# Optimization experiments

Hardware: AMD Instinct MI355X
Metric: run time of the kernel (lower is better)

The kernel has to match this reference:

```python
"""One layer of a hybrid autoregressive decoder trunk (Griffin-style parallel gated merge).

Inputs: x (BATCH, SEQ, D_MODEL) float32 plus per-layer parameters (leading DEPTH axis) and one
shared T5 relative-position bias table. Output: (BATCH, SEQ, D_MODEL).

Layer:  h = RMSNorm(x)
        [u | q | k_cmp v_cmp k_slc v_slc k_win v_win | nsa gates | branch gates] = h @ W_in
        y_a = Up_a( GLU( S5(u) ) ),   y_b = Up_b( NSA(q, k/v per branch, gates, T5 bias) )
        x  += ( sigmoid(g_a) * y_a + sigmoid(g_b) * y_b ) @ W_out
        x  += SwiGLU(RMSNorm(x))
Final RMSNorm.
"""
import math
import jax, jax.numpy as jnp
from jax import lax
import numpy as np

D_MODEL = 1024
BATCH = 1
SEQ = 16384
DEPTH = 1

EPS = 1e-6
SSM_WIDTH = 512
SSM_GROUP = 16
SSM_GROUPS = SSM_WIDTH // SSM_GROUP
SSM_STATE = 64
DT_MIN = 1e-3
DT_MAX = 1e-1
NSA_HEADS = 8
NSA_KV_HEADS = 2
GQA_RATIO = NSA_HEADS // NSA_KV_HEADS
HEAD_DIM = 64
NSA_WIDTH = NSA_HEADS * HEAD_DIM
KV_WIDTH = NSA_KV_HEADS * HEAD_DIM
CMP_LEN = 32
CMP_STRIDE = 16
CMP_HIDDEN = 256
SLC_LEN = 64
N_SEL = 16
N_LOCAL = 2
WINDOW = 512
Q_BLOCK = 128
BIG = 1e4
REL_BUCKETS = 32
REL_MAX_DIST = 128
D_FF = -(-8 * D_MODEL // (3 * 256)) * 256

IN_SIZES = [SSM_WIDTH, NSA_WIDTH] + [KV_WIDTH] * 6 + [3 * NSA_HEADS, 2 * D_MODEL]
IN_COLS = sum(IN_SIZES)
IN_SPLITS = [int(v) for v in np.cumsum(IN_SIZES)[:-1]]


def rmsnorm(x, g):
    x32 = x.astype(jnp.float32)
    y = x32 * lax.rsqrt(jnp.mean(x32 * x32, axis=-1, keepdims=True) + EPS)
    return (y * g.astype(jnp.float32)).astype(x.dtype)


def masked_softmax(logits, mask):
    l = jnp.where(mask, logits.astype(jnp.float32), -1e30)
    m = jnp.max(l, axis=-1, keepdims=True)
    p = jnp.exp(l - m) * mask
    return p / jnp.maximum(jnp.sum(p, axis=-1, keepdims=True), 1e-30)


def t5_bucket(dist):
    n = jnp.maximum(dist, 0)
    max_exact = REL_BUCKETS // 2
    nf = jnp.maximum(n, 1).astype(jnp.float32)
    large = max_exact + (jnp.log(nf / max_exact) / math.log(REL_MAX_DIST / max_exact)
                         * (REL_BUCKETS - max_exact)).astype(jnp.int32)
    large = jnp.minimum(large, REL_BUCKETS - 1)
    return jnp.where(n < max_exact, n, large)


def head_bias(rel_bias, dist):
    b = rel_bias.astype(jnp.float32)[t5_bucket(dist)]
    b = b.reshape(dist.shape + (NSA_KV_HEADS, GQA_RATIO))
    return jnp.transpose(b, (2, 3, 0, 1))


def s5_mixer(u, a_re, a_im, log_dt, b_re, b_im, c_re, c_im, d, w_glu):
    bsz, s, _ = u.shape
    f32 = jnp.float32
    lam = lax.complex(a_re.astype(f32), a_im.astype(f32))
    dt = jnp.exp(log_dt.astype(f32))[:, None]
    lam_bar = jnp.exp(lam * dt)
    b = lax.complex(b_re.astype(f32), b_im.astype(f32))
    b_bar = ((lam_bar - 1.0) / lam)[..., None] * b
    c = lax.complex(c_re.astype(f32), c_im.astype(f32))
    ug = u.astype(f32).reshape(bsz, s, SSM_GROUPS, SSM_GROUP)
    bu = jnp.einsum("bsgc,gpc->bsgp", ug.astype(jnp.complex64), b_bar)
    a = jnp.broadcast_to(lam_bar, bu.shape)

    def combine(e1, e2):
        a1, x1 = e1
        a2, x2 = e2
        return a1 * a2, a2 * x1 + x2

    _, states = lax.associative_scan(combine, (a, bu), axis=1)
    y = jnp.einsum("bsgp,gcp->bsgc", states, c).real \
        + d.astype(f32).reshape(SSM_GROUPS, SSM_GROUP) * ug
    y = y.reshape(bsz, s, SSM_WIDTH).astype(u.dtype)
    z = jax.nn.gelu(y)
    return z * jax.nn.sigmoid(z @ w_glu)


def compress(k, pos, w1, w2):
    bsz, s = k.shape[0], k.shape[1]
    n_cmp = (s - CMP_LEN) // CMP_STRIDE + 1
    idx = np.arange(n_cmp)[:, None] * CMP_STRIDE + np.arange(CMP_LEN)[None, :]
    blocks = k[:, idx] + pos[None, None, :, None, :]
    blocks = jnp.transpose(blocks, (0, 1, 3, 2, 4)).reshape(bsz, n_cmp, NSA_KV_HEADS, CMP_LEN * HEAD_DIM)
    return jax.nn.gelu(blocks @ w1) @ w2


def nsa_mixer(q, kc, vc, ks, vs, kw, vw, gates, rel_bias):
    bsz, s = q.shape[0], q.shape[1]
    n_cmp = kc.shape[1]
    n_slc = s // SLC_LEN
    n_sel = min(N_SEL, n_slc)
    n_qblk = s // Q_BLOCK
    cmp_end = jnp.asarray(np.arange(n_cmp) * CMP_STRIDE + CMP_LEN - 1, dtype=jnp.int32)
    ratio = SLC_LEN // CMP_STRIDE
    front = CMP_LEN // CMP_STRIDE - 1
    w_ov = [float(v) for v in np.convolve(np.ones(ratio), np.ones(CMP_LEN // CMP_STRIDE))]
    back = ratio * n_slc + len(w_ov) - 1 - front - n_cmp
    ks_t = jnp.transpose(ks.reshape(bsz, n_slc, SLC_LEN, NSA_KV_HEADS, HEAD_DIM), (0, 3, 1, 2, 4))
    vs_t = jnp.transpose(vs.reshape(bsz, n_slc, SLC_LEN, NSA_KV_HEADS, HEAD_DIM), (0, 3, 1, 2, 4))
    pad_w = ((0, 0), (WINDOW, 0), (0, 0), (0, 0))
    kw_pad = jnp.pad(kw, pad_w)
    vw_pad = jnp.pad(vw, pad_w)
    tab_t = rel_bias.astype(jnp.float32).T.reshape(NSA_KV_HEADS, GQA_RATIO, REL_BUCKETS)
    bi = jnp.arange(bsz).reshape(bsz, 1, 1, 1)
    gi = jnp.arange(NSA_KV_HEADS).reshape(1, NSA_KV_HEADS, 1, 1)
    gi6 = jnp.arange(NSA_KV_HEADS).reshape(1, NSA_KV_HEADS, 1, 1, 1, 1)
    ri6 = jnp.arange(GQA_RATIO).reshape(1, 1, GQA_RATIO, 1, 1, 1)
    blk = jnp.arange(n_slc)

    def block(i):
        s0 = i * Q_BLOCK
        t = s0 + jnp.arange(Q_BLOCK)
        qb = lax.dynamic_slice_in_dim(q, s0, Q_BLOCK, axis=1)
        gb = lax.dynamic_slice_in_dim(gates, s0, Q_BLOCK, axis=1)
        dist_c = t[:, None] - cmp_end[None, :]
        logit_c = jnp.einsum("bqgrd,bngd->bgrqn", qb, kc) + head_bias(rel_bias, dist_c)
        p_c = masked_softmax(logit_c, dist_c >= 0)
        o_c = jnp.einsum("bgrqn,bngd->bqgrd", p_c.astype(vc.dtype), vc)
        imp = jnp.pad(p_c.sum(axis=2), ((0, 0), (0, 0), (0, 0), (front, back)))
        p_slc = sum(w_ov[o] * imp[..., o:o + ratio * n_slc:ratio] for o in range(len(w_ov)))
        cur = t // SLC_LEN
        valid = blk[None, :] <= cur[:, None]
        forced = valid & ((blk[None, :] == 0) | (blk[None, :] >= cur[:, None] - (N_LOCAL - 1)))
        score = jnp.where(forced, BIG, jnp.where(valid, p_slc, -BIG))
        _, sel = lax.top_k(score, n_sel)
        ks_g = ks_t[bi, gi, sel]
        vs_g = vs_t[bi, gi, sel]
        pos_s = sel[..., None] * SLC_LEN + jnp.arange(SLC_LEN)
        dist_s = t[None, None, :, None, None] - pos_s
        bias_s = tab_t[gi6, ri6, t5_bucket(dist_s)[:, :, None]]
        logit_s = jnp.einsum("bqgrd,bgqksd->bgrqks", qb, ks_g) + bias_s
        kflat = n_sel * SLC_LEN
        p_s = masked_softmax(logit_s.reshape(bsz, NSA_KV_HEADS, GQA_RATIO, Q_BLOCK, kflat),
                             (dist_s >= 0).reshape(bsz, NSA_KV_HEADS, 1, Q_BLOCK, kflat))
        o_s = jnp.einsum("bgrqk,bgqkd->bqgrd", p_s.astype(vs.dtype),
                         vs_g.reshape(bsz, NSA_KV_HEADS, Q_BLOCK, kflat, HEAD_DIM))
        kwb = lax.dynamic_slice_in_dim(kw_pad, s0, WINDOW + Q_BLOCK, axis=1)
        vwb = lax.dynamic_slice_in_dim(vw_pad, s0, WINDOW + Q_BLOCK, axis=1)
        pos_w = s0 - WINDOW + jnp.arange(WINDOW + Q_BLOCK)
        dist_w = t[:, None] - pos_w[None, :]
        mask_w = (dist_w >= 0) & (dist_w < WINDOW) & (pos_w[None, :] >= 0)
        logit_w = jnp.einsum("bqgrd,bkgd->bgrqk", qb, kwb) + head_bias(rel_bias, dist_w)
        p_w = masked_softmax(logit_w, mask_w)
        o_w = jnp.einsum("bgrqk,bkgd->bqgrd", p_w.astype(vw.dtype), vwb)
        o = gb[..., 0:1] * o_c + gb[..., 1:2] * o_s + gb[..., 2:3] * o_w
        return o.reshape(bsz, Q_BLOCK, NSA_WIDTH)

    out = lax.map(block, jnp.arange(n_qblk))
    return jnp.transpose(out, (1, 0, 2, 3)).reshape(bsz, s, NSA_WIDTH)


def setup_inputs(seed: int = 0) -> dict:
    key = jax.random.key(seed)
    ks = jax.random.split(key, 32)
    nrm = lambda k, shape, scale: jax.random.normal(k, shape, jnp.float32) * scale
    L = DEPTH
    n_idx = jnp.arange(SSM_STATE, dtype=jnp.float32)
    return {
        "x": nrm(ks[0], (BATCH, SEQ, D_MODEL), 1.0),
        "norm_mix_g": 1.0 + nrm(ks[1], (L, D_MODEL), 0.01),
        "w_in": nrm(ks[2], (L, D_MODEL, IN_COLS), D_MODEL ** -0.5),
        "ssm_a_re": -0.5 + nrm(ks[3], (L, SSM_GROUPS, SSM_STATE), 0.01),
        "ssm_a_im": math.pi * n_idx + nrm(ks[4], (L, SSM_GROUPS, SSM_STATE), 0.01),
        "ssm_log_dt": jax.random.uniform(ks[5], (L, SSM_GROUPS), jnp.float32,
                                         math.log(DT_MIN), math.log(DT_MAX)),
        "ssm_b_re": nrm(ks[6], (L, SSM_GROUPS, SSM_STATE, SSM_GROUP), (2 * SSM_GROUP) ** -0.5),
        "ssm_b_im": nrm(ks[7], (L, SSM_GROUPS, SSM_STATE, SSM_GROUP), (2 * SSM_GROUP) ** -0.5),
        "ssm_c_re": nrm(ks[8], (L, SSM_GROUPS, SSM_GROUP, SSM_STATE), SSM_STATE ** -0.5),
        "ssm_c_im": nrm(ks[9], (L, SSM_GROUPS, SSM_GROUP, SSM_STATE), SSM_STATE ** -0.5),
        "ssm_d": nrm(ks[10], (L, SSM_WIDTH), 1.0),
        "ssm_w_glu": nrm(ks[11], (L, SSM_WIDTH, SSM_WIDTH), SSM_WIDTH ** -0.5),
        "w_up_ssm": nrm(ks[12], (L, SSM_WIDTH, D_MODEL), SSM_WIDTH ** -0.5),
        "cmp_pos_k": nrm(ks[13], (L, CMP_LEN, HEAD_DIM), 0.1),
        "cmp_pos_v": nrm(ks[14], (L, CMP_LEN, HEAD_DIM), 0.1),
        "cmp_w1_k": nrm(ks[15], (L, CMP_LEN * HEAD_DIM, CMP_HIDDEN), (CMP_LEN * HEAD_DIM) ** -0.5),
        "cmp_w2_k": nrm(ks[16], (L, CMP_HIDDEN, HEAD_DIM), CMP_HIDDEN ** -0.5),
        "cmp_w1_v": nrm(ks[17], (L, CMP_LEN * HEAD_DIM, CMP_HIDDEN), (CMP_LEN * HEAD_DIM) ** -0.5),
        "cmp_w2_v": nrm(ks[18], (L, CMP_HIDDEN, HEAD_DIM), CMP_HIDDEN ** -0.5),
        "rel_bias": nrm(ks[19], (REL_BUCKETS, NSA_HEADS), 0.5),
        "w_up_nsa": nrm(ks[20], (L, NSA_WIDTH, D_MODEL), NSA_WIDTH ** -0.5),
        "w_out": nrm(ks[21], (L, D_MODEL, D_MODEL), D_MODEL ** -0.5),
        "norm_ffn_g": 1.0 + nrm(ks[22], (L, D_MODEL), 0.01),
        "w_ffn_gate": nrm(ks[23], (L, D_MODEL, D_FF), D_MODEL ** -0.5),
        "w_ffn_up": nrm(ks[24], (L, D_MODEL, D_FF), D_MODEL ** -0.5),
        "w_ffn_down": nrm(ks[25], (L, D_FF, D_MODEL), D_FF ** -0.5),
        "norm_final_g": 1.0 + nrm(ks[26], (D_MODEL,), 0.01),
    }


def reference(x, norm_mix_g, w_in, ssm_a_re, ssm_a_im, ssm_log_dt, ssm_b_re, ssm_b_im,
              ssm_c_re, ssm_c_im, ssm_d, ssm_w_glu, w_up_ssm, cmp_pos_k, cmp_pos_v,
              cmp_w1_k, cmp_w2_k, cmp_w1_v, cmp_w2_v, rel_bias, w_up_nsa, w_out,
              norm_ffn_g, w_ffn_gate, w_ffn_up, w_ffn_down, norm_final_g):
    bsz, s, _ = x.shape
    kv_shape = (bsz, s, NSA_KV_HEADS, HEAD_DIM)
    for l in range(DEPTH):
        h = rmsnorm(x, norm_mix_g[l])
        proj = h @ w_in[l]
        u, q, kc_r, vc_r, ks_r, vs_r, kw_r, vw_r, g_nsa, g_br = jnp.split(proj, IN_SPLITS, axis=-1)
        y_a = s5_mixer(u, ssm_a_re[l], ssm_a_im[l], ssm_log_dt[l], ssm_b_re[l], ssm_b_im[l],
                       ssm_c_re[l], ssm_c_im[l], ssm_d[l], ssm_w_glu[l]) @ w_up_ssm[l]
        qh = q.reshape(bsz, s, NSA_KV_HEADS, GQA_RATIO, HEAD_DIM) * (HEAD_DIM ** -0.5)
        kc = compress(kc_r.reshape(kv_shape), cmp_pos_k[l], cmp_w1_k[l], cmp_w2_k[l])
        vc = compress(vc_r.reshape(kv_shape), cmp_pos_v[l], cmp_w1_v[l], cmp_w2_v[l])
        gates = jax.nn.sigmoid(g_nsa).reshape(bsz, s, NSA_KV_HEADS, GQA_RATIO, 3)
        y_b = nsa_mixer(qh, kc, vc, ks_r.reshape(kv_shape), vs_r.reshape(kv_shape),
                        kw_r.reshape(kv_shape), vw_r.reshape(kv_shape), gates, rel_bias) @ w_up_nsa[l]
        g_a, g_b = jnp.split(jax.nn.sigmoid(g_br), 2, axis=-1)
        x = x + (g_a * y_a + g_b * y_b) @ w_out[l]
        h = rmsnorm(x, norm_ffn_g[l])
        x = x + (jax.nn.silu(h @ w_ffn_gate[l]) * (h @ w_ffn_up[l])) @ w_ffn_down[l]
    return rmsnorm(x, norm_final_g)
```

## Files before the change

kernel.hip:

```cpp
#include <hip/hip_runtime.h>
#include <hip/hip_cooperative_groups.h>
#include <cstdio>
#include <cstdint>
namespace cg = cooperative_groups;

#ifndef MK_N_LAUNCHES
#define MK_N_LAUNCHES 1
#endif

namespace pg8 {
#define PG8_LAS __attribute__((address_space(3)))
typedef unsigned short bf16_t;
typedef short bf16x8 __attribute__((ext_vector_type(8)));
typedef float f32x4 __attribute__((ext_vector_type(4)));
typedef unsigned u32x4 __attribute__((ext_vector_type(4)));
constexpr int BM = 256, BK = 64, HALF = 128, HTB = HALF * BK * 2, STAGE_BYTES = 8 * HTB, NXCD = 8, WGM = 8;

__host__ __device__ __forceinline__ int lds_byte(int r, int c) { const int st = (r >> 4) * 2 + (c >> 5), rr = r & 15, cc = c & 31, ob = rr * 64 + cc * 2; return st * 1024 + (ob ^ (((ob >> 9) & 1) << 5)); }
__host__ __device__ __forceinline__ void stage_rc(int b, int& R, int& C) { const int st = b / 1024, sb = b % 1024, swz = sb ^ (((sb >> 9) & 1) << 5); R = (st >> 1) * 16 + swz / 64; C = (st & 1) * 32 + (swz % 64) / 2; }
__host__ __device__ __forceinline__ int perm32(int rho) { const int n = rho >> 4, i = rho & 15; return 8 * (i >> 2) + 4 * n + (i & 3); }

struct Unit { int pm, pn, ks, seg; };
struct Gemm { const bf16_t* A; const bf16_t* Bt; int M, N, K, ld; const bf16_t* A2; const bf16_t* Bt2; };

struct StaticOrder {
    static constexpr bool SINGLE = false;
    int nM, nN, nwg, G, c;
    __host__ __device__ void init(int M, int N, int G_, int c_) { nM = M / BM; nN = N / BM; nwg = nM * nN; G = G_; c = c_; }
    __host__ __device__ bool next(int i, Unit& u) const {
        const long L = (long)i * G + c; if (L >= nwg) return false;
        int wgid = (int)L; { const int q = nwg / NXCD, r = nwg % NXCD, xcd = wgid % NXCD, off = wgid / NXCD; wgid = (xcd < r ? xcd * (q + 1) : r * (q + 1) + (xcd - r) * q) + off; }
        const int nig = WGM * nN, gid = wgid / nig, fm = gid * WGM, gsz = (nM - fm) < WGM ? (nM - fm) : WGM;
        u.pm = fm + ((wgid % nig) % gsz); u.pn = (wgid % nig) / gsz; u.ks = 0; u.seg = 0; return true;
    }
};
struct TwoSegOrder : StaticOrder {
    __host__ __device__ bool next(int i, Unit& u) const { if (!StaticOrder::next(i >> 1, u)) return false; u.seg = i & 1; return true; }
};
struct CmpOrder {
    static constexpr bool SINGLE = true;
    int G, c, KS;
    __host__ __device__ bool next(int i, Unit& u) const {
        const int L = i * G + c; if (L >= 32 * KS) return false;
        const int tile = L / KS; u.ks = L % KS; u.pm = tile >> 1; u.pn = (tile & 1) + (u.pm >= 8 ? 2 : 0); u.seg = 0; return true;
    }
};

typedef float f32x2_t __attribute__((ext_vector_type(2))); typedef __bf16 bf16x2_t __attribute__((ext_vector_type(2)));
__device__ __forceinline__ unsigned cvt_pk_bf16(float lo, float hi) { f32x2_t v = {lo, hi}; bf16x2_t b = __builtin_convertvector(v, bf16x2_t); return __builtin_bit_cast(unsigned, b); }
__device__ __forceinline__ float bflo(unsigned w) { return __uint_as_float(w << 16); }
__device__ __forceinline__ float bfhi(unsigned w) { return __uint_as_float(w & 0xffff0000u); }
__device__ __forceinline__ float sigm(float x) { return __builtin_amdgcn_rcpf(1.0f + __expf(-x)); }

template <class Epi, class Sched>
__device__ __forceinline__ void gemm_phase(PG8_LAS unsigned char* lds, const Gemm g, const Sched& S, const Epi& E) {
    const int tid = threadIdx.x, wid = __builtin_amdgcn_readfirstlane(tid >> 6), lane = tid & 63, wr = wid >> 2, wc = wid & 3, fr = lane & 15, fq = lane >> 4;
    const int K = g.K, ld = g.ld, nt = K / BK;
    unsigned voffA[2], voffB[2];
#pragma unroll
    for (int i = 0; i < 2; ++i) { int R, C; stage_rc(tid * 16 + i * 8192, R, C); const int Rb = Epi::PERM ? ((R & ~31) + perm32(R & 31)) : R;
        voffA[i] = (unsigned)(R * ld + C) * 2u; voffB[i] = (unsigned)(Rb * ld + C) * 2u; }
    const size_t kstep = (size_t)(BK * 2);
    const size_t hstep = (size_t)HALF * ld * 2;
    const size_t tstep = 2 * hstep;
    const unsigned ldsw = (unsigned)wid * 1024u;
    const int aoff = lds_byte(wr * 64 + fr, fq * 8), boff = lds_byte(wc * 32 + fr, fq * 8);
#define PG8_SA(b, h) (((b) * 2 + (h)) * HTB)
#define PG8_SB(b, h) ((4 + (b) * 2 + (h)) * HTB)
#define PG8_STAGE(bufoff, gbase, voff) do { _Pragma("unroll") for (int _i = 0; _i < 2; ++_i) \
        __builtin_amdgcn_global_load_lds((const unsigned*)((const char*)(gbase) + (voff)[_i]), (PG8_LAS unsigned*)(lds + (bufoff) + ldsw + _i * 8192), 16, 0, 0); } while (0)
#define PG8_LDA(dst, b, h) do { _Pragma("unroll") for (int m = 0; m < 4; ++m) _Pragma("unroll") for (int k = 0; k < 2; ++k) dst[m][k] = *(const PG8_LAS bf16x8*)(lds + PG8_SA(b, h) + aoff + m * 2048 + k * 1024); } while (0)
#define PG8_LDB(dst, b, h) do { _Pragma("unroll") for (int n = 0; n < 2; ++n) _Pragma("unroll") for (int k = 0; k < 2; ++k) dst[n][k] = *(const PG8_LAS bf16x8*)(lds + PG8_SB(b, h) + boff + n * 2048 + k * 1024); } while (0)
#define PG8_MMA(ai, bj, At, Bt) do { __builtin_amdgcn_s_setprio(1); _Pragma("unroll") for (int m = 0; m < 4; ++m) _Pragma("unroll") for (int n = 0; n < 2; ++n) _Pragma("unroll") for (int k = 0; k < 2; ++k) \
        acc[ai][bj][m][n] = __builtin_amdgcn_mfma_f32_16x16x32_bf16(Bt[n][k], At[m][k], acc[ai][bj][m][n], 0, 0, 0); __builtin_amdgcn_s_setprio(0); } while (0)
#define PG8_WAIT_V(n) asm volatile("s_waitcnt vmcnt(" #n ")" ::: "memory")
#define PG8_WAIT_L(n) asm volatile("s_waitcnt lgkmcnt(" #n ")" ::: "memory")
#define PG8_BAR __builtin_amdgcn_s_barrier()
#define PG8_SCHED __builtin_amdgcn_sched_barrier(0)
    Unit cur, nxt; int ui = 0;
    if (!S.next(0, cur)) return;
    f32x4 acc[2][2][4][2];
#pragma unroll
    for (int a = 0; a < 2; ++a)
#pragma unroll
        for (int b = 0; b < 2; ++b)
#pragma unroll
            for (int m = 0; m < 4; ++m)
#pragma unroll
                for (int n = 0; n < 2; ++n) acc[a][b][m][n] = (f32x4){0.f, 0.f, 0.f, 0.f};
    bf16x8 At[4][2], B0[2][2], B1[2][2];
    const char* cA = (const char*)(cur.seg ? g.A2 : g.A) + (size_t)cur.pm * tstep + (size_t)cur.ks * K * 2; const char* cB = (const char*)(cur.seg ? g.Bt2 : g.Bt) + (size_t)cur.pn * tstep + (size_t)cur.ks * K * 2;
    PG8_STAGE(PG8_SB(0, 0), cB, voffB); PG8_STAGE(PG8_SB(0, 1), cB + hstep, voffB); PG8_STAGE(PG8_SA(0, 0), cA, voffA); PG8_STAGE(PG8_SA(0, 1), cA + hstep, voffA);
    if (wr == 1) PG8_BAR;
    PG8_WAIT_V(2); PG8_BAR;
    PG8_STAGE(PG8_SB(1, 0), cB + kstep, voffB); PG8_STAGE(PG8_SA(1, 0), cA + kstep, voffA); PG8_STAGE(PG8_SB(1, 1), cB + hstep + kstep, voffB);
    PG8_WAIT_V(6); PG8_BAR;
    for (;;) {
        const bool has_next = Sched::SINGLE ? false : S.next(ui + 1, nxt);
        const char* nA = has_next ? (const char*)(nxt.seg ? g.A2 : g.A) + (size_t)nxt.pm * tstep + (size_t)nxt.ks * K * 2 : cA; const char* nB = has_next ? (const char*)(nxt.seg ? g.Bt2 : g.Bt) + (size_t)nxt.pn * tstep + (size_t)nxt.ks * K * 2 : cB;
        for (int t = 0; t < nt; t += 2) {
            const bool last = (t == nt - 2);
            const char* a1 = cA + (size_t)(t + 1) * kstep;
            const char* a2 = last ? nA : cA + (size_t)(t + 2) * kstep; const char* b2 = last ? nB : cB + (size_t)(t + 2) * kstep;
            const char* a3 = a2 + kstep; const char* b3 = b2 + kstep;
            PG8_LDB(B0, 0, 0); PG8_LDB(B1, 0, 1); PG8_SCHED; PG8_LDA(At, 0, 0); PG8_STAGE(PG8_SA(1, 1), a1 + hstep, voffA);
            PG8_WAIT_V(8); PG8_WAIT_L(0); PG8_BAR; PG8_MMA(0, 0, At, B0); PG8_MMA(0, 1, At, B1); PG8_BAR; PG8_SCHED;
            PG8_LDA(At, 0, 1); PG8_STAGE(PG8_SB(0, 0), b2, voffB); PG8_STAGE(PG8_SB(0, 1), b2 + hstep, voffB); PG8_STAGE(PG8_SA(0, 0), a2, voffA);
            PG8_WAIT_V(8); PG8_WAIT_L(0); PG8_BAR; PG8_MMA(1, 0, At, B0); PG8_MMA(1, 1, At, B1); PG8_BAR; PG8_SCHED;
            PG8_LDB(B0, 1, 0); PG8_LDB(B1, 1, 1); PG8_SCHED; PG8_LDA(At, 1, 0); PG8_STAGE(PG8_SA(0, 1), a2 + hstep, voffA);
            PG8_WAIT_V(8); PG8_WAIT_L(0); PG8_BAR; PG8_MMA(0, 0, At, B0); PG8_MMA(0, 1, At, B1); PG8_BAR; PG8_SCHED;
            PG8_LDA(At, 1, 1); PG8_STAGE(PG8_SB(1, 0), b3, voffB); PG8_STAGE(PG8_SB(1, 1), b3 + hstep, voffB); PG8_STAGE(PG8_SA(1, 0), a3, voffA);
            PG8_WAIT_V(8); PG8_WAIT_L(0); PG8_BAR; PG8_MMA(1, 0, At, B0); PG8_MMA(1, 1, At, B1); PG8_BAR; PG8_SCHED;
        }
        if (wr == 0) PG8_BAR;
        E(acc, cur, wr, wc, fr, fq);
        if (!has_next) break;
        if (!nxt.seg) {
#pragma unroll
        for (int a = 0; a < 2; ++a)
#pragma unroll
            for (int b = 0; b < 2; ++b)
#pragma unroll
                for (int m = 0; m < 4; ++m)
#pragma unroll
                    for (int n = 0; n < 2; ++n) acc[a][b][m][n] = (f32x4){0.f, 0.f, 0.f, 0.f}; }
        cur = nxt; cA = nA; cB = nB; ++ui;
        if (wr == 1) PG8_BAR;
    }
    PG8_WAIT_V(0);
    PG8_BAR;
#undef PG8_SA
#undef PG8_SB
#undef PG8_STAGE
#undef PG8_LDA
#undef PG8_LDB
#undef PG8_MMA
#undef PG8_WAIT_V
#undef PG8_WAIT_L
#undef PG8_BAR
#undef PG8_SCHED
}
}

constexpr int S = 16384, DM = 1024, INC = 3864, NPJ = 4096, SSW = 512, NSW = 512, HD = 64, DFF = 2816;
constexpr int NGRP = 32, NST = 64, NCMP = 1023;
constexpr int NWAVES = 8;
constexpr int NPH = 12;
constexpr int CMP_KS = 4;
constexpr float EPS = 1e-6f;

constexpr size_t MiB = 1u << 20;
constexpr size_t WS_CTL = 0;
constexpr size_t WS_TAB = 1 * MiB;
constexpr size_t TAB_BF = 0, TAB_CF = 128 * 1024, TAB_LAM = 256 * 1024, TAB_LAM256 = 272 * 1024, TAB_POSB = 288 * 1024, TAB_POSBS = 420 * 1024;
constexpr size_t WS_SSP = 1 * MiB + 512 * 1024;
constexpr size_t WS_F = 2 * MiB;
constexpr size_t WS_KVC = 3 * MiB;
constexpr size_t WS_WIN = 4 * MiB, WS_WGU = 12 * MiB, WS_WD = 23 * MiB, WS_WOUT = 29 * MiB, WS_WA = 31 * MiB, WS_WB = 32 * MiB, WS_WGLU = 33 * MiB, WS_WC1 = 34 * MiB;
constexpr size_t WS_XN = 36 * MiB;
constexpr size_t WS_Z = WS_XN, WS_ZG = WS_XN + 16 * MiB;
constexpr size_t WS_U = 68 * MiB, WS_O = WS_U;
constexpr size_t WS_Q = 84 * MiB;
constexpr size_t WS_KVH = 100 * MiB;
constexpr size_t WS_G = 124 * MiB;
constexpr size_t WS_GN = 188 * MiB;
constexpr size_t WS_MIX = 84 * MiB;
constexpr size_t WS_H = 100 * MiB;
constexpr size_t WS_VTW = 189 * MiB;
constexpr size_t WS_VTS = 193 * MiB;
constexpr size_t WS_KCB = 197 * MiB;
constexpr size_t WS_VTC = 197 * MiB + 512 * 1024;
constexpr size_t WS_PSLAB = 198 * MiB;
constexpr size_t WS_END = 254 * MiB;

constexpr int LDS_BYTES = 163840;

#define GAS __attribute__((address_space(1)))
#define LAS __attribute__((address_space(3)))
typedef unsigned short bf16;
typedef unsigned v4u __attribute__((ext_vector_type(4)));
typedef float f32x4 __attribute__((ext_vector_type(4)));
typedef float f32x2 __attribute__((ext_vector_type(2)));
typedef float f32x16 __attribute__((ext_vector_type(16)));
typedef short bf16x8 __attribute__((ext_vector_type(8)));
#define LDS_WAIT() asm volatile("s_waitcnt lgkmcnt(0)" ::: "memory")
#define VM_WAIT() asm volatile("s_waitcnt vmcnt(0)" ::: "memory")
typedef float f32x2c_t __attribute__((ext_vector_type(2))); typedef __bf16 bf16x2c_t __attribute__((ext_vector_type(2)));
__device__ __forceinline__ unsigned pk2(float lo, float hi) { f32x2c_t v = {lo, hi}; bf16x2c_t b = __builtin_convertvector(v, bf16x2c_t); return __builtin_bit_cast(unsigned, b); }
__device__ __forceinline__ unsigned f2bf(float f) { return pk2(f, 0.f) & 0xffffu; }
__device__ __forceinline__ float bf2f(bf16 v) { return __uint_as_float((unsigned)v << 16); }
using pg8::bflo; using pg8::bfhi; using pg8::sigm; using pg8::cvt_pk_bf16;
__device__ __forceinline__ float gelu_tanh(float y) {
    const float a = 0.7978845608028654f * (y + 0.044715f * y * y * y);
    const float e = __expf(2.0f * a);
    const float th = 1.0f - 2.0f * __builtin_amdgcn_rcpf(e + 1.0f);
    return 0.5f * y * (1.0f + th);
}
__device__ __forceinline__ float wave_sum(float v) {
#pragma unroll
    for (int o = 1; o < 64; o <<= 1) v += __shfl_xor(v, o);
    return v;
}
__device__ __forceinline__ float wave_max(float v) {
#pragma unroll
    for (int o = 1; o < 64; o <<= 1) v = fmaxf(v, __shfl_xor(v, o));
    return v;
}

struct Args { const float* in[27]; float* out; unsigned char* ws; int ph_lo, ph_hi; };

struct Frame {
    LAS unsigned char* lds;
    int tid, lane, wave, G, gw, ngw;
    float* out; unsigned char* ws;
};

using pg8::Unit; using pg8::BM; using pg8::HALF;
struct EpiProj {
    static constexpr bool PERM = true;
    bf16 *U, *Q, *KVH, *Gt, *GN;
    __device__ __forceinline__ void operator()(const f32x4 (&acc)[2][2][4][2], const Unit& u, int wr, int wc, int fr, int fq) const {
        const int row0 = u.pm * BM + wr * 64 + fr, pn = u.pn;
#pragma unroll
        for (int ai = 0; ai < 2; ++ai)
#pragma unroll
            for (int m = 0; m < 4; ++m) { const int row = row0 + ai * HALF + m * 16;
#pragma unroll
                for (int bj = 0; bj < 2; ++bj) { f32x4 v0 = acc[ai][bj][m][0], v1 = acc[ai][bj][m][1]; const int col = bj * HALF + wc * 32 + 8 * fq; bf16* dst;
                    if (pn < 2) dst = U + (size_t)row * 512 + pn * 256 + col;
                    else if (pn < 4) { v0 = v0 * (0.125f * 1.4426950408889634f); v1 = v1 * (0.125f * 1.4426950408889634f); dst = Q + (size_t)row * 512 + (pn - 2) * 256 + col; }
                    else if (pn < 7) dst = KVH + ((size_t)((pn - 4) * 4 + (col >> 6)) * S + row) * 64 + (col & 63);
                    else { v0 = (f32x4){sigm(v0[0]), sigm(v0[1]), sigm(v0[2]), sigm(v0[3])}; v1 = (f32x4){sigm(v1[0]), sigm(v1[1]), sigm(v1[2]), sigm(v1[3])};
                        if (pn < 15) dst = Gt + (size_t)row * 2048 + (pn - 7) * 256 + col; else { if (col >= 32) continue; dst = GN + (size_t)row * 32 + col; } }
                    v4u w; w.x = cvt_pk_bf16(v0[0], v0[1]); w.y = cvt_pk_bf16(v0[2], v0[3]); w.z = cvt_pk_bf16(v1[0], v1[1]); w.w = cvt_pk_bf16(v1[2], v1[3]);
                    *(v4u*)dst = w; } }
    }
};
struct EpiCmp {
    static constexpr bool PERM = false;
    float* C;
    __device__ __forceinline__ void operator()(const f32x4 (&acc)[2][2][4][2], const Unit& u, int wr, int wc, int fr, int fq) const {
        const int row0 = u.pm * BM + wr * 64 + fr, col0 = (u.pn & 1) * BM + wc * 32 + 4 * fq; float* base = C + (size_t)u.ks * 4096 * 512;
#pragma unroll
        for (int ai = 0; ai < 2; ++ai)
#pragma unroll
            for (int m = 0; m < 4; ++m) { float* rowp = base + (size_t)(row0 + ai * HALF + m * 16) * 512 + col0;
#pragma unroll
                for (int bj = 0; bj < 2; ++bj)
#pragma unroll
                    for (int n = 0; n < 2; ++n) *(f32x4*)(rowp + bj * HALF + n * 16) = acc[ai][bj][m][n]; }
    }
};
struct EpiGlu {
    static constexpr bool PERM = true;
    const bf16* Z; bf16* ZG;
    __device__ __forceinline__ void operator()(const f32x4 (&acc)[2][2][4][2], const Unit& u, int wr, int wc, int fr, int fq) const {
        const int row0 = u.pm * BM + wr * 64 + fr;
#pragma unroll
        for (int ai = 0; ai < 2; ++ai)
#pragma unroll
            for (int m = 0; m < 4; ++m) { const int row = row0 + ai * HALF + m * 16;
#pragma unroll
                for (int bj = 0; bj < 2; ++bj) { const f32x4 v0 = acc[ai][bj][m][0], v1 = acc[ai][bj][m][1]; const size_t off = (size_t)row * 512 + u.pn * BM + bj * HALF + wc * 32 + 8 * fq;
                    const v4u z = *(const v4u*)(Z + off); v4u w;
                    w.x = cvt_pk_bf16(bflo(z.x) * sigm(v0[0]), bfhi(z.x) * sigm(v0[1])); w.y = cvt_pk_bf16(bflo(z.y) * sigm(v0[2]), bfhi(z.y) * sigm(v0[3]));
                    w.z = cvt_pk_bf16(bflo(z.z) * sigm(v1[0]), bfhi(z.z) * sigm(v1[1])); w.w = cvt_pk_bf16(bflo(z.w) * sigm(v1[2]), bfhi(z.w) * sigm(v1[3]));
                    *(v4u*)(ZG + off) = w; } }
    }
};
struct EpiMix2 {
    static constexpr bool PERM = true;
    const bf16* Gt; bf16* MIX;
    __device__ __forceinline__ void operator()(f32x4 (&acc)[2][2][4][2], const Unit& u, int wr, int wc, int fr, int fq) const {
        const int row0 = u.pm * BM + wr * 64 + fr;
#pragma unroll
        for (int ai = 0; ai < 2; ++ai)
#pragma unroll
            for (int m = 0; m < 4; ++m) { const int row = row0 + ai * HALF + m * 16;
#pragma unroll
                for (int bj = 0; bj < 2; ++bj) { const int col = u.pn * BM + bj * HALF + wc * 32 + 8 * fq;
                    const v4u gb = *(const v4u*)(Gt + (size_t)row * 2048 + 1024 + col);
                    const float b8[8] = {bflo(gb.x), bfhi(gb.x), bflo(gb.y), bfhi(gb.y), bflo(gb.z), bfhi(gb.z), bflo(gb.w), bfhi(gb.w)};
                    if (u.seg == 0) { const v4u ga = *(const v4u*)(Gt + (size_t)row * 2048 + col);
                        const float a8[8] = {bflo(ga.x), bfhi(ga.x), bflo(ga.y), bfhi(ga.y), bflo(ga.z), bfhi(ga.z), bflo(ga.w), bfhi(ga.w)};
#pragma unroll
                        for (int e = 0; e < 4; ++e) { acc[ai][bj][m][0][e] *= a8[e] * __builtin_amdgcn_rcpf(b8[e]); acc[ai][bj][m][1][e] *= a8[4 + e] * __builtin_amdgcn_rcpf(b8[4 + e]); }
                    } else { const f32x4 v0 = acc[ai][bj][m][0], v1 = acc[ai][bj][m][1]; v4u w;
                        w.x = cvt_pk_bf16(v0[0] * b8[0], v0[1] * b8[1]); w.y = cvt_pk_bf16(v0[2] * b8[2], v0[3] * b8[3]); w.z = cvt_pk_bf16(v1[0] * b8[4], v1[1] * b8[5]); w.w = cvt_pk_bf16(v1[2] * b8[6], v1[3] * b8[7]);
                        *(v4u*)(MIX + (size_t)row * 1024 + col) = w; } } }
    }
};
struct EpiRes {
    static constexpr bool PERM = false;
    const float* base; float* out;
    __device__ __forceinline__ void operator()(const f32x4 (&acc)[2][2][4][2], const Unit& u, int wr, int wc, int fr, int fq) const {
        const int row0 = u.pm * BM + wr * 64 + fr, col0 = u.pn * BM + wc * 32 + 4 * fq;
#pragma unroll
        for (int ai = 0; ai < 2; ++ai)
#pragma unroll
            for (int m = 0; m < 4; ++m) { const size_t off = (size_t)(row0 + ai * HALF + m * 16) * 1024 + col0;
#pragma unroll
                for (int bj = 0; bj < 2; ++bj)
#pragma unroll
                    for (int n = 0; n < 2; ++n) { const f32x4 b = *(const f32x4*)(base + off + bj * HALF + n * 16); *(f32x4*)(out + off + bj * HALF + n * 16) = b + acc[ai][bj][m][n]; } }
    }
};
struct EpiResNorm {
    static constexpr bool PERM = false;
    const float* base; float* out; bf16* XN; float* SSP; LAS float* part;
    __device__ __forceinline__ void operator()(const f32x4 (&acc)[2][2][4][2], const Unit& u, int wr, int wc, int fr, int fq) const {
        const int row0 = u.pm * BM + wr * 64 + fr, col0 = u.pn * BM + wc * 32 + 4 * fq;
#pragma unroll
        for (int ai = 0; ai < 2; ++ai)
#pragma unroll
            for (int m = 0; m < 4; ++m) { const size_t off = (size_t)(row0 + ai * HALF + m * 16) * 1024 + col0; float ss = 0.f;
#pragma unroll
                for (int bj = 0; bj < 2; ++bj)
#pragma unroll
                    for (int n = 0; n < 2; ++n) { const f32x4 b = *(const f32x4*)(base + off + bj * HALF + n * 16); const f32x4 x1 = b + acc[ai][bj][m][n]; *(f32x4*)(out + off + bj * HALF + n * 16) = x1;
                        *(unsigned long long*)(XN + off + bj * HALF + n * 16) = (unsigned long long)cvt_pk_bf16(x1[0], x1[1]) | ((unsigned long long)cvt_pk_bf16(x1[2], x1[3]) << 32);
                        ss += (x1[0] * x1[0] + x1[1] * x1[1]) + (x1[2] * x1[2] + x1[3] * x1[3]); }
                ss += __shfl_xor(ss, 16); ss += __shfl_xor(ss, 32);
                if (fq == 0) part[(ai * HALF + wr * 64 + m * 16 + fr) * 4 + wc] = ss; }
        asm volatile("s_waitcnt lgkmcnt(0)" ::: "memory"); __builtin_amdgcn_s_barrier(); asm volatile("" ::: "memory");
        if (threadIdx.x < 256) { const f32x4 p = *(const LAS f32x4*)(part + threadIdx.x * 4); SSP[(size_t)(u.pm * BM + threadIdx.x) * 4 + u.pn] = (p[0] + p[1]) + (p[2] + p[3]); }
    }
};
struct EpiFfn {
    static constexpr bool PERM = true;
    bf16* H; const float* SSP;
    __device__ __forceinline__ void operator()(const f32x4 (&acc)[2][2][4][2], const Unit& u, int wr, int wc, int fr, int fq) const {
        const int row0 = u.pm * BM + wr * 64 + fr;
#pragma unroll
        for (int ai = 0; ai < 2; ++ai)
#pragma unroll
            for (int m = 0; m < 4; ++m) { const int row = row0 + ai * HALF + m * 16;
                const f32x4 sp = *(const f32x4*)(SSP + (size_t)row * 4); const float rs = 1.0f / sqrtf(((sp[0] + sp[1]) + (sp[2] + sp[3])) * (1.f / 1024.f) + 1e-6f);
                float r[8];
#pragma unroll
                for (int n = 0; n < 2; ++n)
#pragma unroll
                    for (int e = 0; e < 4; ++e) { const float gt = acc[ai][0][m][n][e] * rs, up = acc[ai][1][m][n][e] * rs; r[n * 4 + e] = gt * sigm(gt) * up; }
                v4u w; w.x = cvt_pk_bf16(r[0], r[1]); w.y = cvt_pk_bf16(r[2], r[3]); w.z = cvt_pk_bf16(r[4], r[5]); w.w = cvt_pk_bf16(r[6], r[7]);
                *(v4u*)(H + (size_t)row * DFF + u.pn * HALF + wc * 32 + 8 * fq) = w; }
    }
};

struct TrDesc { const float* src; bf16* dst; int ld, ncols, dld, drow, kb, nb; const float* gain; };
__device__ __forceinline__ void tr_load(const TrDesc& d, float (&v)[32], int lane) {
    const int k0 = 64 * d.kb, c = 32 * d.nb + (lane & 31); const bool ok = c < d.ncols; const float* p = d.src + (size_t)(k0 + (lane >> 5)) * d.ld + c;
#pragma unroll
    for (int i = 0; i < 32; ++i) v[i] = ok ? p[(size_t)(2 * i) * d.ld] : 0.f;
    if (d.gain) {
#pragma unroll
        for (int i = 0; i < 32; ++i) v[i] *= d.gain[k0 + 2 * i + (lane >> 5)]; }
}
__device__ __forceinline__ void tr_finish(const TrDesc& d, const float (&v)[32], LAS float* scr, int lane) {
#pragma unroll
    for (int i = 0; i < 32; ++i) scr[(2 * i + (lane >> 5)) * 33 + (lane & 31)] = v[i];
    LDS_WAIT();
    const int cc = lane & 7, k0 = 64 * d.kb;
#pragma unroll
    for (int j = 0; j < 4; ++j) { const int n = (lane >> 3) + 8 * j; const LAS float* s = scr + (8 * cc) * 33 + n;
        v4u o; o.x = pk2(s[0 * 33], s[1 * 33]); o.y = pk2(s[2 * 33], s[3 * 33]); o.z = pk2(s[4 * 33], s[5 * 33]); o.w = pk2(s[6 * 33], s[7 * 33]);
        *(v4u*)(d.dst + (size_t)(d.drow + n) * d.dld + k0 + 8 * cc) = o; }
    LDS_WAIT();
}
__device__ __forceinline__ void rms_row_to_bf16(const float* xrow, const float* gain, bf16* orow, int lane) {
    const f32x4* xr = (const f32x4*)xrow + lane; const f32x4* gr = (const f32x4*)gain + lane;
    f32x4 v[4]; float s = 0.f;
#pragma unroll
    for (int j = 0; j < 4; ++j) { v[j] = xr[64 * j]; s += (v[j].x * v[j].x + v[j].y * v[j].y) + (v[j].z * v[j].z + v[j].w * v[j].w); }
    const float rstd = 1.0f / sqrtf(wave_sum(s) * (1.f / DM) + EPS);
    unsigned long long* o8 = (unsigned long long*)orow + lane;
#pragma unroll
    for (int j = 0; j < 4; ++j) { const f32x4 gq = gr[64 * j];
        o8[64 * j] = (unsigned long long)pk2(v[j].x * rstd * gq.x, v[j].y * rstd * gq.y) | ((unsigned long long)pk2(v[j].z * rstd * gq.z, v[j].w * rstd * gq.w) << 32); }
}
__device__ __forceinline__ void rms_rows2_to_bf16(const float* x0, const float* x1, const float* gain, bf16* o0, bf16* o1, int lane) {
    const f32x4* xa = (const f32x4*)x0 + lane; const f32x4* xb = (const f32x4*)x1 + lane; const f32x4* gr = (const f32x4*)gain + lane;
    f32x4 va[4], vb[4]; float sa = 0.f, sb = 0.f;
#pragma unroll
    for (int j = 0; j < 4; ++j) { va[j] = xa[64 * j]; vb[j] = xb[64 * j]; }
#pragma unroll
    for (int j = 0; j < 4; ++j) { sa += (va[j].x * va[j].x + va[j].y * va[j].y) + (va[j].z * va[j].z + va[j].w * va[j].w); sb += (vb[j].x * vb[j].x + vb[j].y * vb[j].y) + (vb[j].z * vb[j].z + vb[j].w * vb[j].w); }
    const float ra = 1.0f / sqrtf(wave_sum(sa) * (1.f / DM) + EPS), rb = 1.0f / sqrtf(wave_sum(sb) * (1.f / DM) + EPS);
    unsigned long long* pa = (unsigned long long*)o0 + lane; unsigned long long* pb = (unsigned long long*)o1 + lane;
#pragma unroll
    for (int j = 0; j < 4; ++j) { const f32x4 gq = gr[64 * j];
        pa[64 * j] = (unsigned long long)pk2(va[j].x * ra * gq.x, va[j].y * ra * gq.y) | ((unsigned long long)pk2(va[j].z * ra * gq.z, va[j].w * ra * gq.w) << 32);
        pb[64 * j] = (unsigned long long)pk2(vb[j].x * rb * gq.x, vb[j].y * rb * gq.y) | ((unsigned long long)pk2(vb[j].z * rb * gq.z, vb[j].w * rb * gq.w) << 32); }
}
__device__ __forceinline__ void rms_row_f32(float* xrow, const float* gain, int lane) {
    f32x4* xr = (f32x4*)xrow + lane; const f32x4* gr = (const f32x4*)gain + lane;
    f32x4 v[4]; float s = 0.f;
#pragma unroll
    for (int j = 0; j < 4; ++j) { v[j] = xr[64 * j]; s += (v[j].x * v[j].x + v[j].y * v[j].y) + (v[j].z * v[j].z + v[j].w * v[j].w); }
    const float rstd = 1.0f / sqrtf(wave_sum(s) * (1.f / DM) + EPS);
#pragma unroll
    for (int j = 0; j < 4; ++j) { const f32x4 gq = gr[64 * j]; xr[64 * j] = v[j] * rstd * gq; }
}
__device__ __forceinline__ void s5_tables(const Frame& F, const Args& args, int g, int part) {
    const int lane = F.lane;
    const float* are = args.in[3]; const float* aim = args.in[4]; const float* ldt = args.in[5]; const float* bre = args.in[6]; const float* bim = args.in[7]; const float* cre = args.in[8]; const float* cim = args.in[9];
    const double dt = exp((double)ldt[g]);
    if (part == 0) {   const int p = lane; const double ar = are[g * 64 + p], ai = aim[g * 64 + p];
        const double er = exp(ar * dt), lr = er * cos(ai * dt), li = er * sin(ai * dt);
        ((f32x2*)(F.ws + WS_TAB + TAB_LAM))[g * 64 + p] = (f32x2){(float)lr, (float)li};
        const double e2 = exp(ar * dt * 256.0), l2r = e2 * cos(ai * dt * 256.0), l2i = e2 * sin(ai * dt * 256.0);
        ((f32x2*)(F.ws + WS_TAB + TAB_LAM256))[g * 64 + p] = (f32x2){(float)l2r, (float)l2i}; }
    if (part >= 1 && part <= 4) { const int nt = part - 1; const int col = 32 * nt + (lane & 31), p = col >> 1, ri = col & 1;
        const double ar = are[g * 64 + p], ai = aim[g * 64 + p];
        const double er = exp(ar * dt), lr = er * cos(ai * dt) - 1.0, li = er * sin(ai * dt);
        const double den = ar * ar + ai * ai, kr = (lr * ar + li * ai) / den, ki = (li * ar - lr * ai) / den;
        float v[8];
#pragma unroll
        for (int j = 0; j < 8; ++j) { const int c = 8 * (lane >> 5) + j; const double br = bre[(g * 64 + p) * 16 + c], bi = bim[(g * 64 + p) * 16 + c];
            v[j] = (float)(ri ? (kr * bi + ki * br) : (kr * br - ki * bi)); }
        v4u o; o.x = pk2(v[0], v[1]); o.y = pk2(v[2], v[3]); o.z = pk2(v[4], v[5]); o.w = pk2(v[6], v[7]);
        ((v4u*)(F.ws + WS_TAB + TAB_BF))[(g * 4 + nt) * 64 + lane] = o; }
    if (part == 5)
#pragma unroll
    for (int ks = 0; ks < 4; ++ks) { const int ch = lane & 15; float v[8];
#pragma unroll
        for (int j = 0; j < 8; ++j) { const int k = 32 * ks + 8 * (lane >> 4) + j, p = k >> 1, ri = k & 1; v[j] = ri ? -cim[(g * 16 + ch) * 64 + p] : cre[(g * 16 + ch) * 64 + p]; }
        v4u o; o.x = pk2(v[0], v[1]); o.y = pk2(v[2], v[3]); o.z = pk2(v[4], v[5]); o.w = pk2(v[6], v[7]);
        ((v4u*)(F.ws + WS_TAB + TAB_CF))[(g * 4 + ks) * 64 + lane] = o; }
}
__device__ __forceinline__ void p0_prologue(const Frame& F, const Args& args) {
    LAS float* scr = (LAS float*)(F.lds + F.wave * 16384);
    const int gw = F.gw, NGW = F.ngw, lane = F.lane;
    if (F.wave == 0 && blockIdx.x < 192) s5_tables(F, args, (int)blockIdx.x & 31, (int)blockIdx.x >> 5);
    else if (F.wave == 1 || F.wave == 2) {
        for (int it = (int)blockIdx.x * 2 + (F.wave - 1); it < 512; it += F.G * 2) { const int kv = it >> 8, part = (it >> 2) & 63, cgp = it & 3;
            const float* pos = kv ? args.in[14] : args.in[13]; const float* w1 = kv ? args.in[17] : args.in[15]; float a = 0.f; const int r0 = 32 * part; float wv[32];
#pragma unroll
            for (int i = 0; i < 32; ++i) wv[i] = w1[(size_t)(r0 + i) * 256 + cgp * 64 + lane];
#pragma unroll
            for (int i = 0; i < 32; ++i) a += pos[r0 + i] * wv[i];
            ((float*)(F.ws + WS_TAB + TAB_POSB))[(kv * 64 + part) * 256 + cgp * 64 + lane] = a; }
    }
    { v4u* z = (v4u*)(F.ws + WS_WIN + (size_t)3872 * 1024 * 2); const int n16 = 224 * 1024 * 2 / 16;
      for (int i = blockIdx.x * 512 + F.tid; i < n16; i += F.G * 512) z[i] = (v4u){0u, 0u, 0u, 0u}; }
    bf16* WIN = (bf16*)(F.ws + WS_WIN); bf16* WGU = (bf16*)(F.ws + WS_WGU); bf16* WD = (bf16*)(F.ws + WS_WD); bf16* WOUT = (bf16*)(F.ws + WS_WOUT);
    bf16* WA = (bf16*)(F.ws + WS_WA); bf16* WB = (bf16*)(F.ws + WS_WB); bf16* WGLU = (bf16*)(F.ws + WS_WGLU); bf16* WC1 = (bf16*)(F.ws + WS_WC1);
    constexpr int I1 = 16 * 56, I2 = 16 * 64, I3 = 16, IGLU = 8 * 16, IUP = 8 * 32, IOUT = 16 * 32, IFF = 16 * 88, IDN = 44 * 32, ICM = 16 * 8;
    constexpr int NITEMS = I1 + I2 + I3 + IGLU + 2 * IUP + IOUT + 2 * IFF + IDN + 4 * ICM;
    auto desc = [&](int it) -> TrDesc {
        int r = it;
        if (r < I1) return TrDesc{args.in[2], WIN, INC, 1792, 1024, 32 * (r % 56), r / 56, r % 56, nullptr}; r -= I1;
        if (r < I2) return TrDesc{args.in[2] + 1816, WIN, INC, 2048, 1024, 1792 + 32 * (r % 64), r / 64, r % 64, nullptr}; r -= I2;
        if (r < I3) return TrDesc{args.in[2] + 1792, WIN, INC, 24, 1024, 3840, r, 0, nullptr}; r -= I3;
        if (r < IGLU) return TrDesc{args.in[11], WGLU, 512, 512, 512, 32 * (r % 16), r / 16, r % 16, nullptr}; r -= IGLU;
        if (r < IUP) return TrDesc{args.in[12], WA, 1024, 1024, 512, 32 * (r % 32), r / 32, r % 32, nullptr}; r -= IUP;
        if (r < IUP) return TrDesc{args.in[20], WB, 1024, 1024, 512, 32 * (r % 32), r / 32, r % 32, nullptr}; r -= IUP;
        if (r < IOUT) return TrDesc{args.in[21], WOUT, 1024, 1024, 1024, 32 * (r % 32), r / 32, r % 32, nullptr}; r -= IOUT;
        if (r < IFF) { const int nb = r % 88; return TrDesc{args.in[23], WGU, DFF, DFF, 1024, (nb >> 2) * 256 + (nb & 3) * 32, r / 88, nb, args.in[22]}; } r -= IFF;
        if (r < IFF) { const int nb = r % 88; return TrDesc{args.in[24], WGU, DFF, DFF, 1024, (nb >> 2) * 256 + (nb & 3) * 32 + 128, r / 88, nb, args.in[22]}; } r -= IFF;
        if (r < IDN) return TrDesc{args.in[25], WD, 1024, 1024, DFF, 32 * (r % 32), r / 32, r % 32, nullptr}; r -= IDN;
        const int q = r / ICM, rr = r % ICM;
        return TrDesc{((q >> 1) ? args.in[17] : args.in[15]) + (size_t)(q & 1) * 1024 * 256, WC1, 256, 256, 1024, q * 256 + 32 * (rr % 8), rr / 8, rr % 8, nullptr};
    };
    if (gw < NITEMS) {
        TrDesc dc = desc(gw); float vc[32]; tr_load(dc, vc, lane);
#pragma unroll 1
        for (int it = gw; it < NITEMS; it += NGW) {
            const bool more = it + NGW < NITEMS; TrDesc dn = desc(more ? it + NGW : it); float vn[32]; tr_load(dn, vn, lane);
            tr_finish(dc, vc, scr, lane);
            dc = dn;
#pragma unroll
            for (int i = 0; i < 32; ++i) vc[i] = vn[i];
        }
    }
    bf16* XN = (bf16*)(F.ws + WS_XN);
    for (int m = gw; m < S; m += 2 * NGW) rms_rows2_to_bf16(args.in[0] + (size_t)m * DM, args.in[0] + (size_t)(m + NGW) * DM, args.in[1], XN + (size_t)m * DM, XN + (size_t)(m + NGW) * DM, lane);
}

__device__ __forceinline__ int crow(int r, int hi) { return (r & 3) + 8 * (r >> 2) + 4 * hi; }
template <bool FINAL>
__device__ __forceinline__ void s5_unit(const Frame& F, const Args& args, int c, int g, LAS unsigned char* wl, LAS unsigned char* wx) {
    const int lane = F.lane, hi = lane >> 5;
    const bf16* U = (const bf16*)(F.ws + WS_U); bf16* Z = (bf16*)(F.ws + WS_Z);
    bf16x8 bfg[4], cfg[4], ua[8];
#pragma unroll
    for (int sub = 0; sub < 8; ++sub) ua[sub] = *(const bf16x8*)(U + (size_t)(c * 256 + sub * 32 + (lane & 31)) * 512 + g * 16 + 8 * hi);
#pragma unroll
    for (int nt = 0; nt < 4; ++nt) bfg[nt] = ((const bf16x8*)(F.ws + WS_TAB + TAB_BF))[(g * 4 + nt) * 64 + lane];
    const f32x2 lam = ((const f32x2*)(F.ws + WS_TAB + TAB_LAM))[g * 64 + lane];
    f32x2* Fst = (f32x2*)(F.ws + WS_F);
    float xr = 0.f, xi = 0.f, dsk = 0.f;
    if (FINAL) {
#pragma unroll
        for (int ks = 0; ks < 4; ++ks) cfg[ks] = ((const bf16x8*)(F.ws + WS_TAB + TAB_CF))[(g * 4 + ks) * 64 + lane];
        dsk = args.in[10][g * 16 + (lane & 15)];
        const f32x2 L2 = ((const f32x2*)(F.ws + WS_TAB + TAB_LAM256))[g * 64 + lane];
#pragma unroll 1
        for (int cp0 = 0; cp0 < c; cp0 += 16) { f32x2 fb[16];
#pragma unroll
            for (int i = 0; i < 16; ++i) fb[i] = Fst[(min(cp0 + i, c - 1) * 32 + g) * 64 + lane];
#pragma unroll
            for (int i = 0; i < 16; ++i) if (cp0 + i < c) { const float nr = L2.x * xr - L2.y * xi + fb[i].x, ni = L2.x * xi + L2.y * xr + fb[i].y; xr = nr; xi = ni; } }
    }
#pragma unroll
    for (int sub = 0; sub < 8; ++sub) {
        const int t0 = c * 256 + sub * 32;
        const bf16x8 a = ua[sub];
        if (FINAL) *(LAS bf16x8*)(wx + (lane & 31) * 32 + hi * 16) = a;
#pragma unroll
        for (int nt = 0; nt < 4; ++nt) { f32x16 acc = {}; acc = __builtin_amdgcn_mfma_f32_32x32x16_bf16(a, bfg[nt], acc, 0, 0, 0);
#pragma unroll
            for (int r = 0; r < 16; ++r) ((LAS float*)wl)[crow(r, hi) * 128 + 32 * nt + (lane & 31)] = acc[r]; }
        LDS_WAIT();
        f32x2 bu[32];
#pragma unroll
        for (int tk = 0; tk < 32; ++tk) bu[tk] = ((const LAS f32x2*)wl)[tk * 64 + lane];
        LDS_WAIT();
#pragma unroll
        for (int tk = 0; tk < 32; ++tk) { const float nr = lam.x * xr - lam.y * xi + bu[tk].x, ni = lam.x * xi + lam.y * xr + bu[tk].y; xr = nr; xi = ni;
            if (FINAL) ((LAS unsigned*)wl)[tk * 128 + ((lane + 4 * tk) & 63)] = pk2(xr, xi); }
        if (FINAL) {
            LDS_WAIT();
            LAS unsigned short* zt = (LAS unsigned short*)(wx + 1024);
#pragma unroll
            for (int mt = 0; mt < 2; ++mt) { f32x4 y4 = {0.f, 0.f, 0.f, 0.f}; const int row = 16 * mt + (lane & 15);
#pragma unroll
                for (int ks = 0; ks < 4; ++ks) { const bf16x8 xa = *(const LAS bf16x8*)(wl + row * 512 + ((64 * ks + 16 * (lane >> 4) + 16 * row) & 255)); y4 = __builtin_amdgcn_mfma_f32_16x16x32_bf16(xa, cfg[ks], y4, 0, 0, 0); }
#pragma unroll
                for (int r = 0; r < 4; ++r) { const int tok = 16 * mt + 4 * (lane >> 4) + r; const float uu = bf2f(((const LAS unsigned short*)wx)[tok * 16 + (lane & 15)]);
                    zt[tok * 16 + (lane & 15)] = (unsigned short)f2bf(gelu_tanh(y4[r] + dsk * uu)); } }
            LDS_WAIT();
            *(v4u*)(Z + (size_t)(t0 + (lane >> 1)) * 512 + g * 16 + 8 * (lane & 1)) = *(const LAS v4u*)(wx + 1024 + lane * 16);
            LDS_WAIT();
        }
    }
    if (!FINAL) Fst[(c * 32 + g) * 64 + lane] = (f32x2){xr, xi};
}

__device__ __forceinline__ int krow(int s, int h, int j) { return 16 * s + 8 * (j >> 2) + 4 * h + (j & 3); }
__device__ __forceinline__ void cmp_l2_unit(const Frame& F, const Args& args, int kv, int g, int n, LAS float* hb, const LAS float* w2s) {
    const int lane = F.lane; const float* P1 = F.out;
    float o = 0.f;
    if (n < NCMP) {
        const int rt = kv * 2048 + g * 1024 + n;
        const float* posb = (const float*)(F.ws + WS_TAB + TAB_POSBS) + kv * 256;
#pragma unroll
        for (int i = 0; i < 4; ++i) { const int j = lane + 64 * i; float a = 0.f;
#pragma unroll
            for (int ks = 0; ks < CMP_KS; ++ks) a += P1[((size_t)ks * 4096 + rt) * 512 + j] + P1[((size_t)ks * 4096 + rt + 1) * 512 + 256 + j];
            a += posb[j];
            hb[j] = gelu_tanh(a); }
        LDS_WAIT();
#pragma unroll 8
        for (int j = 0; j < 256; ++j) o += hb[j] * w2s[j * 64 + lane];
    }
    if (kv == 0) ((bf16*)(F.ws + WS_KCB))[((size_t)g * 1024 + n) * 64 + lane] = (bf16)f2bf(o);
    else { const int grp = n >> 5, kk = n & 31, sx = kk >> 4, rem = kk & 15, hh = (rem >> 2) & 1, j = ((rem >> 3) << 2) | (rem & 3), d0 = lane >> 5, ln = hh * 32 + (lane & 31);
        ((bf16*)(F.ws + WS_VTC))[((((size_t)(g * 32 + grp) * 2 + d0) * 2 + sx) * 64 + ln) * 8 + j] = (bf16)f2bf(o); }
    LDS_WAIT();
}
__device__ __forceinline__ void vtw_item(const Frame& F, int g, int grp, LAS unsigned short* tl) {
    const int lane = F.lane, hi = lane >> 5; const bf16* V = (const bf16*)(F.ws + WS_KVH) + (size_t)(10 + g) * S * 64 + (size_t)32 * grp * 64;
#pragma unroll
    for (int e = 0; e < 4; ++e) ((LAS v4u*)tl)[lane + 64 * e] = ((const v4u*)V)[lane + 64 * e];
    LDS_WAIT();
#pragma unroll
    for (int d0 = 0; d0 < 2; ++d0)
#pragma unroll
        for (int sx = 0; sx < 2; ++sx) { unsigned w[4];
#pragma unroll
            for (int jj = 0; jj < 4; ++jj) { const unsigned a = tl[krow(sx, hi, 2 * jj) * 64 + 32 * d0 + (lane & 31)], b = tl[krow(sx, hi, 2 * jj + 1) * 64 + 32 * d0 + (lane & 31)]; w[jj] = a | (b << 16); }
            ((v4u*)(F.ws + WS_VTW))[(((size_t)(g * 512 + grp) * 2 + d0) * 2 + sx) * 64 + lane] = (v4u){w[0], w[1], w[2], w[3]}; }
    LDS_WAIT();
}
__device__ __forceinline__ int kap(int ks, int q, int j) { return 16 * (2 * ks + (j >> 2)) + 4 * q + (j & 3); }
__device__ __forceinline__ void vts_item(const Frame& F, int g, int blk, LAS unsigned short* tl) {
    const int lane = F.lane, q = lane >> 4; const bf16* V = (const bf16*)(F.ws + WS_KVH) + (size_t)(6 + g) * S * 64 + (size_t)64 * blk * 64;
#pragma unroll
    for (int e = 0; e < 8; ++e) ((LAS v4u*)tl)[lane + 64 * e] = ((const v4u*)V)[lane + 64 * e];
    LDS_WAIT();
#pragma unroll
    for (int dt = 0; dt < 4; ++dt)
#pragma unroll
        for (int ks = 0; ks < 2; ++ks) { unsigned w[4];
#pragma unroll
            for (int jj = 0; jj < 4; ++jj) { const unsigned a = tl[kap(ks, q, 2 * jj) * 64 + 16 * dt + (lane & 15)], b = tl[kap(ks, q, 2 * jj + 1) * 64 + 16 * dt + (lane & 15)]; w[jj] = a | (b << 16); }
            ((v4u*)(F.ws + WS_VTS))[(((size_t)(g * 256 + blk) * 4 + dt) * 2 + ks) * 64 + lane] = (v4u){w[0], w[1], w[2], w[3]}; }
    LDS_WAIT();
}

constexpr int AT_SC = 0;
constexpr int AT_SEL = 67584;
constexpr int AT_CNT = AT_SEL + 4096;
constexpr int AT_LIST = AT_CNT + 1024;
constexpr int AT_BT = AT_LIST + 32768;
constexpr int AT_PARK = AT_BT + 4096;
constexpr int AT_TILE = AT_PARK + 32768;
constexpr int AT_END = AT_TILE + 16384;
static_assert(AT_END <= LDS_BYTES - 64, "attention LDS map");
constexpr int PSLOTS = 832, PSLAB = 458752;
constexpr int PML_OFF = PSLOTS * 512;
constexpr int SCS = 264;
constexpr int XRN = 624;

__device__ __forceinline__ bf16x8 pack8(float a0, float a1, float a2, float a3, float a4, float a5, float a6, float a7) {
    v4u w; w.x = cvt_pk_bf16(a0, a1); w.y = cvt_pk_bf16(a2, a3); w.z = cvt_pk_bf16(a4, a5); w.w = cvt_pk_bf16(a6, a7); return __builtin_bit_cast(bf16x8, w);
}
__device__ __forceinline__ float xmax32(float v) { auto r = __builtin_amdgcn_permlane32_swap(__float_as_uint(v), __float_as_uint(v), false, false); return fmaxf(__uint_as_float(r[0]), __uint_as_float(r[1])); }
__device__ __forceinline__ float xsum32(float v) { auto r = __builtin_amdgcn_permlane32_swap(__float_as_uint(v), __float_as_uint(v), false, false); return __uint_as_float(r[0]) + __uint_as_float(r[1]); }
__device__ __forceinline__ float xmax16(float v) { auto r = __builtin_amdgcn_permlane16_swap(__float_as_uint(v), __float_as_uint(v), false, false); return fmaxf(__uint_as_float(r[0]), __uint_as_float(r[1])); }
__device__ __forceinline__ float xsum16(float v) { auto r = __builtin_amdgcn_permlane16_swap(__float_as_uint(v), __float_as_uint(v), false, false); return __uint_as_float(r[0]) + __uint_as_float(r[1]); }
__device__ __forceinline__ float max16(const f32x16& a) {
    const float m0 = fmaxf(fmaxf(a[0], a[1]), fmaxf(a[2], a[3])), m1 = fmaxf(fmaxf(a[4], a[5]), fmaxf(a[6], a[7])), m2 = fmaxf(fmaxf(a[8], a[9]), fmaxf(a[10], a[11])), m3 = fmaxf(fmaxf(a[12], a[13]), fmaxf(a[14], a[15]));
    return fmaxf(fmaxf(m0, m1), fmaxf(m2, m3)); }
__device__ __forceinline__ float sum16(const f32x16& a) {
    const float s0 = (a[0] + a[1]) + (a[2] + a[3]), s1 = (a[4] + a[5]) + (a[6] + a[7]), s2 = (a[8] + a[9]) + (a[10] + a[11]), s3 = (a[12] + a[13]) + (a[14] + a[15]);
    return (s0 + s1) + (s2 + s3); }
__device__ __forceinline__ int fenc(float f) { int k = __float_as_int(f); return k ^ ((k >> 31) & 0x7fffffff); }
__device__ __forceinline__ float fdec(int k) { return __int_as_float(k ^ ((k >> 31) & 0x7fffffff)); }
#define MFMA32(a, b, c) __builtin_amdgcn_mfma_f32_32x32x16_bf16((a), (b), (c), 0, 0, 0)
#define MFMA16(a, b, c) __builtin_amdgcn_mfma_f32_16x16x32_bf16((a), (b), (c), 0, 0, 0)
#define DPPI(x, ctrl) __builtin_amdgcn_update_dpp(0, (x), (ctrl), 0xF, 0xF, false)

struct AttnPtrs { const bf16* Q; const bf16* KCB; const bf16x8* VTC; const bf16* KW; const bf16x8* VTW; const bf16* KS; const bf16x8* VTS; const bf16* GN; bf16* O; };

__device__ __forceinline__ void attn_stageA(const AttnPtrs& P, int lane, int wave, int tile0, int g, LAS unsigned char* lds) {
    const int hi = lane >> 5, c32 = lane & 31, ti = c32 >> 2, hr = c32 & 3, h = g * 4 + hr, t0 = tile0 + 8 * wave, t = t0 + ti;
    LAS float* scores = (LAS float*)(lds + AT_SC) + (8 * wave) * SCS; const LAS float* BT = (const LAS float*)(lds + AT_BT); LAS int* sel = (LAS int*)(lds + AT_SEL) + (8 * wave) * 16;
    for (int k = lane; k < 8 * SCS / 4; k += 64) ((LAS f32x4*)scores)[k] = (f32x4){0.f, 0.f, 0.f, 0.f};
    bf16x8 bq[4];
#pragma unroll
    for (int ks = 0; ks < 4; ++ks) bq[ks] = *(const bf16x8*)(P.Q + (size_t)t * 512 + h * 64 + 16 * ks + 8 * hi);
    const float cb = BT[hr * 256 + 64];
    const float g0 = bf2f(P.GN[(size_t)t * 32 + h * 3 + 0]), g2 = bf2f(P.GN[(size_t)t * 32 + h * 3 + 2]);
    {   LAS float* XR = (LAS float*)(lds + AT_LIST);
        for (int i = wave * 64 + lane; i < 4 * XRN; i += NWAVES * 64) { const int hh = i / XRN, d = 575 - (i - hh * XRN); XR[i] = (d < 0 || d >= 512) ? -1e30f : BT[hh * 256 + 191 - min(d, 127)]; } }
    LDS_WAIT();
    const int tid = wave * 64 + lane; LAS unsigned char* tb = lds + AT_TILE;
    const int ldrow = tid >> 3, ldch = tid & 7; const unsigned stoff = (tid < 256) ? (unsigned)(ldrow * 128 + ((ldch ^ (ldrow & 7)) << 4)) : (unsigned)(8192 + (tid - 256) * 16);
    const unsigned kof = (unsigned)(c32 * 128), ksw = (unsigned)(c32 & 7);
#define KFRAG(buf, ks) (*(const LAS bf16x8*)(tb + (buf) * 4096 + kof + ((((ks) * 2 + hi) ^ ksw) << 4)))
#define VFRAG(buf, f) (*(const LAS bf16x8*)(tb + 8192 + (buf) * 4096 + ((f) * 64 + lane) * 16))
#define STAGE_LOAD(Kp, kmax, VTp, gmax, n0v) ((tid < 256) ? *(const v4u*)((Kp) + (size_t)min((n0v) + ldrow, (kmax)) * 64 + ldch * 8) : *(const v4u*)((VTp) + (size_t)min((n0v) >> 5, (gmax)) * 256 + (tid - 256)))
#define STAGE_WRITE(v, buf) (*(LAS v4u*)(tb + (buf) * 4096 + stoff) = (v))
#define FRAG_WAIT(fr) asm volatile("s_waitcnt lgkmcnt(0)" : "+v"(fr[0]), "+v"(fr[1]), "+v"(fr[2]), "+v"(fr[3]) :: "memory")
#define KLOAD(kfr, buf) bf16x8 kfr[4]; { _Pragma("unroll") for (int ks = 0; ks < 4; ++ks) kfr[ks] = KFRAG(buf, ks); FRAG_WAIT(kfr); }
#define VLOAD(vfr, buf) bf16x8 vfr[4]; { _Pragma("unroll") for (int f = 0; f < 4; ++f) vfr[f] = VFRAG(buf, f); }
#define PVACC(o0v, o1v, vfr, a) do { const bf16x8 p0_ = pack8(a[0], a[1], a[2], a[3], a[4], a[5], a[6], a[7]), p1_ = pack8(a[8], a[9], a[10], a[11], a[12], a[13], a[14], a[15]); FRAG_WAIT(vfr); \
        o0v = MFMA32(vfr[0], p0_, o0v); o0v = MFMA32(vfr[1], p1_, o0v); o1v = MFMA32(vfr[2], p0_, o1v); o1v = MFMA32(vfr[3], p1_, o1v); } while (0)
    constexpr float SM_THR = 8.0f;
#define REF_EVENT(a, mref, started, d, fs) { const float tm_ = xmax32(max16(a)); const bool need_ = started ? (tm_ > SM_THR) : (tm_ > -1e29f); d = 0.f; fs = 1.f; \
        if (__any(need_)) { d = need_ ? tm_ : 0.f; fs = (need_ && started) ? __builtin_amdgcn_exp2f(-d) : 1.f; mref += d; started = started || need_; _Pragma("unroll") for (int r = 0; r < 16; ++r) a[r] -= d; } }
    const int ncb = (tile0 + 63 >= 31) ? min((tile0 + 63 - 31) / 16 + 1, NCMP) : 0, ntc = (ncb + 31) >> 5;
    const int nfar = (t0 >= 144) ? (t0 - 144) / 16 + 1 : 0;
#define CSCORE(a, buf, n0v, farv, refv) do { KLOAD(kfr_, buf) { const float ini_ = ((farv) ? cb : 0.f) - (refv); _Pragma("unroll") for (int r = 0; r < 16; ++r) a[r] = ini_; } \
        _Pragma("unroll") for (int ks = 0; ks < 4; ++ks) a = MFMA32(kfr_[ks], bq[ks], a); \
        if (!(farv)) { _Pragma("unroll") for (int r = 0; r < 16; ++r) { const int dist = t - (16 * ((n0v) + crow(r, hi)) + 31); a[r] += BT[hr * 256 + 191 - max(min(dist, 127), -1)]; } } } while (0)
#define STAGE_PROLOGUE(Kp, kmax, VTp, gmax, nbase, ntl) v4u RA, RB; { RA = STAGE_LOAD(Kp, kmax, VTp, gmax, nbase); STAGE_WRITE(RA, 0); RB = STAGE_LOAD(Kp, kmax, VTp, gmax, (nbase) + 32 * min(1, (ntl) - 1)); __syncthreads(); }
    float mc = 0.f, lc = 0.f; bool stc = false;
    if (ntc > 0) {
        STAGE_PROLOGUE(P.KCB, 1023, P.VTC, 31, 0, ntc)
#define C1STEP(iv, BUF, RL, RW) { const int i = (iv); if (i >= ntc) break; const int n0 = 32 * i; RL = STAGE_LOAD(P.KCB, 1023, P.VTC, 31, 32 * min(i + 2, ntc - 1)); \
            const bool far = (n0 + 32 <= nfar); f32x16 a; CSCORE(a, BUF, n0, far, mc); \
            float d_, fs_; REF_EVENT(a, mc, stc, d_, fs_) lc *= fs_; \
            _Pragma("unroll") for (int r = 0; r < 16; ++r) a[r] = __builtin_amdgcn_exp2f(a[r]); \
            lc += xsum32(sum16(a)); STAGE_WRITE(RW, (BUF) ^ 1); __syncthreads(); }
        for (int ib = 0; ; ib += 2) { C1STEP(ib, 0, RA, RB) C1STEP(ib + 1, 1, RB, RA) }
#undef C1STEP
    }
    {   const float invl = 1.0f / fmaxf(lc, 1e-30f); f32x16 oc0 = {}, oc1 = {}; float carry = 0.f;
#define CIMP(a, n0v) do { float mq[4], cq[4]; \
            _Pragma("unroll") for (int qg = 0; qg < 4; ++qg) { float mv = (2.0f * (a[4 * qg] + a[4 * qg + 1] + a[4 * qg + 2]) + a[4 * qg + 3]) * invl, cv = a[4 * qg + 3] * invl; \
                mv += __int_as_float(DPPI(__float_as_int(mv), 0xB1)); mv += __int_as_float(DPPI(__float_as_int(mv), 0x4E)); \
                cv += __int_as_float(DPPI(__float_as_int(cv), 0xB1)); cv += __int_as_float(DPPI(__float_as_int(cv), 0x4E)); mq[qg] = mv; cq[qg] = cv; } \
            float oth[4]; \
            _Pragma("unroll") for (int qg = 0; qg < 4; ++qg) { auto rr = __builtin_amdgcn_permlane32_swap(__float_as_uint(cq[qg]), __float_as_uint(cq[qg]), false, false); oth[qg] = __uint_as_float(hi ? rr[0] : rr[1]); } \
            _Pragma("unroll") for (int qg = 0; qg < 4; ++qg) { const float tot = mq[qg] + (hi ? oth[qg] : (qg ? oth[qg - 1] : carry)); if (hr == 0) scores[ti * SCS + (((n0v) + 8 * qg + 4 * hi) >> 2)] = tot; } \
            carry = oth[3]; } while (0)
        if (ntc > 0) {
            STAGE_PROLOGUE(P.KCB, 1023, P.VTC, 31, 0, ntc)
#define C2STEP(iv, BUF, RL, RW) { const int i = (iv); if (i >= ntc) break; const int n0 = 32 * i; RL = STAGE_LOAD(P.KCB, 1023, P.VTC, 31, 32 * min(i + 2, ntc - 1)); \
                const bool far = (n0 + 32 <= nfar); f32x16 a; CSCORE(a, BUF, n0, far, mc); VLOAD(vfr_, BUF) \
                _Pragma("unroll") for (int r = 0; r < 16; ++r) a[r] = __builtin_amdgcn_exp2f(a[r]); \
                CIMP(a, n0); PVACC(oc0, oc1, vfr_, a); STAGE_WRITE(RW, (BUF) ^ 1); __syncthreads(); }
            for (int ib = 0; ; ib += 2) { C2STEP(ib, 0, RA, RB) C2STEP(ib + 1, 1, RB, RA) }
#undef C2STEP
            { const int jn = ntc * 8; if (jn < 256 && hi == 0 && hr == 0) scores[ti * SCS + jn] = carry; }
        }
#undef CIMP
        {   LAS unsigned char* park = lds + AT_PARK + (((8 * wave + ti) * 4 + hr) * 64) * 2;
            const float gs = g0 * invl;
#pragma unroll
            for (int d0 = 0; d0 < 2; ++d0)
#pragma unroll
                for (int r4 = 0; r4 < 4; ++r4) { const f32x16& Wd = d0 ? oc1 : oc0; const int dim = 32 * d0 + 8 * r4 + 4 * hi;
                    *(LAS unsigned long long*)(park + dim * 2) = (unsigned long long)cvt_pk_bf16(Wd[4 * r4] * gs, Wd[4 * r4 + 1] * gs) | ((unsigned long long)cvt_pk_bf16(Wd[4 * r4 + 2] * gs, Wd[4 * r4 + 3] * gs) << 32); } } }
#undef CSCORE
    {   float mw = 0.f, lw = 0.f; bool stw = false; f32x16 o0 = {}, o1 = {};
        const int nlo = max(t0 - 511, 0) & ~31, nhi = (t0 + 7) & ~31;
        const int nlb = max(tile0 - 511, 0) & ~31, ntw = (((tile0 + 63) & ~31) - nlb) / 32 + 1;
        const LAS float* xrb = (const LAS float*)(lds + AT_LIST) + hr * XRN + (575 - ti + 4 * hi);
        STAGE_PROLOGUE(P.KW, S - 1, P.VTW, 511, nlb, ntw)
#define WSTEP(iv, BUF, RL, RW) { const int i = (iv); if (i >= ntw) break; const int n0 = nlb + 32 * i; RL = STAGE_LOAD(P.KW, S - 1, P.VTW, 511, nlb + 32 * min(i + 2, ntw - 1)); \
            if (n0 >= nlo && n0 <= nhi) { const bool mid = (n0 >= t0 - 504) && (n0 <= t0 - 144); \
                f32x16 a; if (mid) { const float ini_ = cb - mw; _Pragma("unroll") for (int r = 0; r < 16; ++r) a[r] = ini_; } \
                else { const LAS float* xr_ = xrb + (n0 - t0); _Pragma("unroll") for (int r = 0; r < 16; ++r) a[r] = xr_[(r & 3) + 8 * (r >> 2)] - mw; } \
                { KLOAD(kfr_, BUF) _Pragma("unroll") for (int ks = 0; ks < 4; ++ks) a = MFMA32(kfr_[ks], bq[ks], a); } VLOAD(vfr_, BUF) \
                float d_, fs_; REF_EVENT(a, mw, stw, d_, fs_) if (fs_ != 1.f || d_ != 0.f) { lw *= fs_; o0 = o0 * fs_; o1 = o1 * fs_; } \
                _Pragma("unroll") for (int r = 0; r < 16; ++r) a[r] = __builtin_amdgcn_exp2f(a[r]); \
                lw += xsum32(sum16(a)); PVACC(o0, o1, vfr_, a); } \
            STAGE_WRITE(RW, (BUF) ^ 1); __syncthreads(); }
        for (int ib = 0; ; ib += 2) { WSTEP(ib, 0, RA, RB) WSTEP(ib + 1, 1, RB, RA) }
#undef WSTEP
        const float sc = g2 / fmaxf(lw, 1e-30f);
        LAS unsigned char* park = lds + AT_PARK + (((8 * wave + ti) * 4 + hr) * 64) * 2;
#pragma unroll
        for (int d0 = 0; d0 < 2; ++d0)
#pragma unroll
            for (int r4 = 0; r4 < 4; ++r4) { const f32x16& Od = d0 ? o1 : o0; const int dim = 32 * d0 + 8 * r4 + 4 * hi; const unsigned long long w = *(const LAS unsigned long long*)(park + dim * 2); const unsigned lo = (unsigned)w, hw = (unsigned)(w >> 32);
                *(LAS unsigned long long*)(park + dim * 2) = (unsigned long long)cvt_pk_bf16(bflo(lo) + Od[4 * r4] * sc, bfhi(lo) + Od[4 * r4 + 1] * sc) | ((unsigned long long)cvt_pk_bf16(bflo(hw) + Od[4 * r4 + 2] * sc, bfhi(hw) + Od[4 * r4 + 3] * sc) << 32); } }
#undef REF_EVENT
#undef STAGE_PROLOGUE
#undef PVACC
#undef KLOAD
#undef FRAG_WAIT
#undef VLOAD
#undef KFRAG
#undef VFRAG
#undef STAGE_LOAD
#undef STAGE_WRITE
    LDS_WAIT();
    {   const int cur = tile0 >> 6, i = lane >> 3, s8 = lane & 7;
        if (cur + 1 <= 16) { for (int e = lane; e < 8 * 16; e += 64) sel[e] = e & 15; }
        else {
            float sv[32];
#pragma unroll
            for (int k = 0; k < 32; ++k) { const int j = s8 + 8 * k; sv[k] = (j >= 1 && j <= cur - 2) ? scores[i * SCS + j] : -3e38f; }
            if (s8 == 0) { sel[i * 16 + 0] = 0; sel[i * 16 + 1] = cur - 1; sel[i * 16 + 2] = cur; }
            for (int it = 3; it < 16; ++it) {
                float bv = sv[0]; int bj = s8;
#pragma unroll
                for (int k = 1; k < 32; ++k) if (sv[k] > bv) { bv = sv[k]; bj = s8 + 8 * k; }
#define SEL_STEP(ctrl) { const float ov = __int_as_float(DPPI(__float_as_int(bv), ctrl)); const int oj = DPPI(bj, ctrl); if (ov > bv || (ov == bv && oj < bj)) { bv = ov; bj = oj; } }
                SEL_STEP(0xB1) SEL_STEP(0x4E) SEL_STEP(0x141)
#undef SEL_STEP
                if (s8 == 0) sel[i * 16 + it] = bj;
#pragma unroll
                for (int k = 0; k < 32; ++k) if (bj == s8 + 8 * k) sv[k] = -3e38f;
            }
        }
    }
}

__device__ __forceinline__ void s_scores(const bf16x8 (&kf)[8], const bf16x8 q0, const bf16x8 q1, bool cst, float cbs, const LAS float* BT, int hd, int tt, int j, int q, float sub, f32x4 (&sa)[4]) {
    if (cst) {
#pragma unroll
        for (int mt = 0; mt < 4; ++mt) { const float ini = cbs - sub; sa[mt] = (f32x4){ini, ini, ini, ini}; } }
    else { const LAS float* xb = BT + hd * 256 + (191 - tt + 64 * j + 4 * q);
#pragma unroll
        for (int mt = 0; mt < 4; ++mt)
#pragma unroll
            for (int r = 0; r < 4; ++r) sa[mt][r] = xb[16 * mt + r] - sub; }
#pragma unroll
    for (int mt = 0; mt < 4; ++mt) { sa[mt] = MFMA16(kf[mt * 2], q0, sa[mt]); sa[mt] = MFMA16(kf[mt * 2 + 1], q1, sa[mt]); }
}
template <bool MASKED> __device__ __forceinline__ void s_softmax(f32x4 (&sa)[4], float& tm, float& ls) {
    tm = sa[0][0];
#pragma unroll
    for (int mt = 0; mt < 4; ++mt)
#pragma unroll
        for (int r = 0; r < 4; ++r) tm = fmaxf(tm, sa[mt][r]);
    tm = xmax32(xmax16(tm)); ls = 0.f;
#pragma unroll
    for (int mt = 0; mt < 4; ++mt)
#pragma unroll
        for (int r = 0; r < 4; ++r) { const float e = __builtin_amdgcn_exp2f(sa[mt][r] - tm); sa[mt][r] = (!MASKED || sa[mt][r] > -1e29f) ? e : 0.f; ls += sa[mt][r]; }
    ls = xsum32(xsum16(ls));
}
__device__ __forceinline__ void load_kf(const AttnPtrs& P, int lane, int j, bf16x8 (&kf)[8]) {
    const bf16* kp = P.KS + (size_t)(64 * j + (lane & 15)) * 64 + 8 * (lane >> 4);
#pragma unroll
    for (int mt = 0; mt < 4; ++mt) { kf[mt * 2] = *(const bf16x8*)(kp + (size_t)mt * 16 * 64); kf[mt * 2 + 1] = *(const bf16x8*)(kp + (size_t)mt * 16 * 64 + 32); }
}
__device__ __forceinline__ void load_vf(const AttnPtrs& P, int lane, int j, bf16x8 (&vf)[8]) {
    const bf16x8* vt = P.VTS + (size_t)j * 8 * 64 + lane;
#pragma unroll
    for (int e = 0; e < 8; ++e) vf[e] = vt[e * 64];
}
__device__ __forceinline__ void s_chunk(const bf16x8 (&kf)[8], const bf16x8 (&vf)[8], int j, int ch, int n, bool cst, float cbs, const LAS float* BT, const LAS unsigned short* list,
                                        const LAS unsigned char* qt, unsigned char* slab, int tile0, int c, int q, int hd, int hs) {
    const int sidx = 4 * ch + (c >> 2); const bool valid = sidx < n; const int sl = (int)list[j * 64 + (valid ? sidx : 0)]; const int tokl = sl / 13, r = tokl * 4 + hd;
    const LAS unsigned char* qr = qt + r * 128; const bf16x8 q0 = *(const LAS bf16x8*)(qr + ((q ^ (r & 7)) << 4)), q1 = *(const LAS bf16x8*)(qr + (((q + 4) ^ (r & 7)) << 4));
    float tm = ((const LAS float*)(qt + 65536))[r], ls; f32x4 sa[4]; bool second = false;
#pragma unroll 1
    for (;;) {
        s_scores(kf, q0, q1, cst, cbs, BT, hd, tile0 + tokl, j, q, tm, sa);
        if (second) { float mx = sa[0][0];
#pragma unroll
            for (int mt = 0; mt < 4; ++mt)
#pragma unroll
                for (int r4 = 0; r4 < 4; ++r4) mx = fmaxf(mx, sa[mt][r4]);
            mx = xmax32(xmax16(mx)); tm += mx;
#pragma unroll
            for (int mt = 0; mt < 4; ++mt)
#pragma unroll
                for (int r4 = 0; r4 < 4; ++r4) sa[mt][r4] -= mx; }
        ls = 0.f;
#pragma unroll
        for (int mt = 0; mt < 4; ++mt)
#pragma unroll
            for (int r4 = 0; r4 < 4; ++r4) { sa[mt][r4] = __builtin_amdgcn_exp2f(sa[mt][r4]); ls += sa[mt][r4]; }
        ls = xsum32(xsum16(ls));
        if (second || !__any(!(ls < 1e30f))) break;
        second = true; }
    const bf16x8 p0 = pack8(sa[0][0], sa[0][1], sa[0][2], sa[0][3], sa[1][0], sa[1][1], sa[1][2], sa[1][3]), p1 = pack8(sa[2][0], sa[2][1], sa[2][2], sa[2][3], sa[3][0], sa[3][1], sa[3][2], sa[3][3]);
    unsigned char* po = slab + ((size_t)(sl * 4 + hd) * 64 + 16 * q) * 2;
    unsigned pw[8];
#pragma unroll
    for (int dt = 0; dt < 4; ++dt) { f32x4 oa = {0.f, 0.f, 0.f, 0.f}; oa = MFMA16(vf[dt * 2], p0, oa); oa = MFMA16(vf[dt * 2 + 1], p1, oa); pw[2 * dt] = cvt_pk_bf16(oa[0], oa[1]); pw[2 * dt + 1] = cvt_pk_bf16(oa[2], oa[3]); }
    if (valid) { *(v4u*)po = (v4u){pw[0], pw[1], pw[2], pw[3]}; *(v4u*)(po + 16) = (v4u){pw[4], pw[5], pw[6], pw[7]}; }
    if (valid && q == 0) *(f32x2*)(slab + PML_OFF + (size_t)(sl * 4 + hd) * 8) = (f32x2){tm, ls};
}
__device__ __forceinline__ void attn_stageB(const AttnPtrs& P, int lane, int wave, int tile0, int g, LAS unsigned char* lds, unsigned char* slab) {
    const int T = tile0 >> 6, c = lane & 15, q = lane >> 4, hd = c & 3, hs = g * 4 + hd;
    if (T <= 15) return;
    LAS unsigned* cnt = (LAS unsigned*)(lds + AT_CNT); const LAS unsigned short* list = (const LAS unsigned short*)(lds + AT_LIST); const LAS float* BT = (const LAS float*)(lds + AT_BT);
    const LAS unsigned char* qt = lds + AT_SC;
    const float cbs = BT[hd * 256 + 64];
#define GRAB_ISSUE(tv) { tv = 0; if (lane == 0) tv = (int)__hip_atomic_fetch_add(&cnt[0], 1u, __ATOMIC_RELAXED, __HIP_MEMORY_SCOPE_WORKGROUP); }
#define GRAB_TAKE(tv, jv, nv) { jv = (int)__builtin_amdgcn_readfirstlane(tv) + 1; nv = 0; if (jv <= T - 2) nv = (int)__builtin_amdgcn_readfirstlane((int)cnt[jv]); }
    bf16x8 KA[8], VA[8], KB[8], VB[8];
    int jc, nc, jn, nn;
    { int t0_, t1_; GRAB_ISSUE(t0_) GRAB_ISSUE(t1_) GRAB_TAKE(t0_, jc, nc) if (jc > T - 2) return; GRAB_TAKE(t1_, jn, nn) }
    load_kf(P, lane, jc, KA); load_vf(P, lane, jc, VA);
    load_kf(P, lane, min(jn, T - 2), KB); load_vf(P, lane, min(jn, T - 2), VB);
#define BSTEP(KX, VX) { int t2_; GRAB_ISSUE(t2_) \
        { const bool cst = (jc <= T - 3);        \
          if (nc > 0) s_chunk(KX, VX, jc, 0, nc, cst, cbs, BT, list, qt, slab, tile0, c, q, hd, hs); \
          if (nc > 4) s_chunk(KX, VX, jc, 1, nc, cst, cbs, BT, list, qt, slab, tile0, c, q, hd, hs); \
          if (nc > 8) { _Pragma("unroll 1") for (int ch = 2; 4 * ch < nc; ++ch) s_chunk(KX, VX, jc, ch, nc, cst, cbs, BT, list, qt, slab, tile0, c, q, hd, hs); } } \
        int j2_, n2_; GRAB_TAKE(t2_, j2_, n2_) \
        load_kf(P, lane, min(j2_, T - 2), KX); load_vf(P, lane, min(j2_, T - 2), VX); \
        jc = jn; nc = nn; jn = j2_; nn = n2_; }
    do { BSTEP(KA, VA) BSTEP(KB, VB) } while (jc <= T - 2);
#undef BSTEP
#undef GRAB_ISSUE
#undef GRAB_TAKE
}
struct SState { float M, L; f32x4 O[4]; };
__device__ __forceinline__ void s_merge(SState& st, float m, float l, const f32x4 (&o)[4]) {
    const float mn = fmaxf(st.M, m), a0 = __builtin_amdgcn_exp2f(st.M - mn), a1 = __builtin_amdgcn_exp2f(m - mn);
    st.L = st.L * a0 + l * a1; st.M = mn;
#pragma unroll
    for (int dt = 0; dt < 4; ++dt) st.O[dt] = st.O[dt] * a0 + o[dt] * a1;
}
__device__ __forceinline__ void attn_stageC_forced(const AttnPtrs& P, int lane, int wave, int tile0, int g, LAS unsigned char* lds, SState (&st)[2]) {
    const int T = tile0 >> 6, c = lane & 15, q = lane >> 4, hd = c & 3, hs = g * 4 + hd; const LAS float* BT = (const LAS float*)(lds + AT_BT); const float cbs = BT[hd * 256 + 64];
    bf16x8 q0[2], q1[2];
#pragma unroll
    for (int k = 0; k < 2; ++k) { const int tt = tile0 + 8 * wave + 4 * k + (c >> 2); q0[k] = *(const bf16x8*)(P.Q + (size_t)tt * 512 + hs * 64 + 8 * q); q1[k] = *(const bf16x8*)(P.Q + (size_t)tt * 512 + hs * 64 + 32 + 8 * q);
        st[k].M = -1e30f; st[k].L = 0.f;
#pragma unroll
        for (int dt = 0; dt < 4; ++dt) st[k].O[dt] = (f32x4){0.f, 0.f, 0.f, 0.f}; }
    const int nf = T <= 15 ? T + 1 : 3;
    auto fblk = [&](int it) -> int { return T <= 15 ? it : (it == 0 ? 0 : (it == 1 ? T - 1 : T)); };
    bf16x8 kf[8], vf[8]; load_kf(P, lane, fblk(0), kf); load_vf(P, lane, fblk(0), vf);
#pragma unroll 1
    for (int it = 0; it < nf; ++it) { const int j = fblk(it);
        bf16x8 kn[8]; load_kf(P, lane, fblk(min(it + 1, nf - 1)), kn);
        const bool cst = (j <= T - 3);
#pragma unroll
        for (int k = 0; k < 2; ++k) { const int tt = tile0 + 8 * wave + 4 * k + (c >> 2);
            f32x4 sa[4]; s_scores(kf, q0[k], q1[k], cst, cbs, BT, hd, tt, j, q, 0.f, sa);
            float tm, ls; s_softmax<true>(sa, tm, ls);
            const bf16x8 p0 = pack8(sa[0][0], sa[0][1], sa[0][2], sa[0][3], sa[1][0], sa[1][1], sa[1][2], sa[1][3]), p1 = pack8(sa[2][0], sa[2][1], sa[2][2], sa[2][3], sa[3][0], sa[3][1], sa[3][2], sa[3][3]);
            f32x4 ob[4];
#pragma unroll
            for (int dt = 0; dt < 4; ++dt) { ob[dt] = (f32x4){0.f, 0.f, 0.f, 0.f}; ob[dt] = MFMA16(vf[dt * 2], p0, ob[dt]); ob[dt] = MFMA16(vf[dt * 2 + 1], p1, ob[dt]); }
            s_merge(st[k], tm, ls, ob); }
#pragma unroll
        for (int e = 0; e < 8; ++e) kf[e] = kn[e];
        if (it + 1 < nf) load_vf(P, lane, fblk(it + 1), vf);
    }
}
__device__ __forceinline__ void attn_stageC_forced_lds(const AttnPtrs& P, int lane, int wave, int tile0, int g, LAS unsigned char* lds, SState (&st)[2]) {
    const int T = tile0 >> 6, c = lane & 15, q = lane >> 4, hd = c & 3, hs = g * 4 + hd; const LAS float* BT = (const LAS float*)(lds + AT_BT); const float cbs = BT[hd * 256 + 64];
    bf16x8 q0[2], q1[2];
#pragma unroll
    for (int k = 0; k < 2; ++k) { const int r = (8 * wave + 4 * k + (c >> 2)) * 4 + hd; const LAS unsigned char* qr = lds + AT_SC + r * 128;
        q0[k] = *(const LAS bf16x8*)(qr + ((q ^ (r & 7)) << 4)); q1[k] = *(const LAS bf16x8*)(qr + (((q + 4) ^ (r & 7)) << 4));
        st[k].M = -1e30f; st[k].L = 0.f;
#pragma unroll
        for (int dt = 0; dt < 4; ++dt) st[k].O[dt] = (f32x4){0.f, 0.f, 0.f, 0.f}; }
#pragma unroll
    for (int it = 0; it < 3; ++it) { const int j = it == 0 ? 0 : (it == 1 ? T - 1 : T); const LAS unsigned char* fb = lds + (it == 2 ? AT_TILE : AT_SC + 32768 + 16384 * it);
        bf16x8 kf[8], vf[8];
#pragma unroll
        for (int mt = 0; mt < 4; ++mt) { const int row = 16 * mt + c; kf[mt * 2] = *(const LAS bf16x8*)(fb + row * 128 + ((q ^ (row & 7)) << 4)); kf[mt * 2 + 1] = *(const LAS bf16x8*)(fb + row * 128 + (((q + 4) ^ (row & 7)) << 4)); }
#pragma unroll
        for (int e = 0; e < 8; ++e) vf[e] = *(const LAS bf16x8*)(fb + 8192 + (e * 64 + lane) * 16);
        const bool cst = (it == 0);
#pragma unroll
        for (int k = 0; k < 2; ++k) { const int tt = tile0 + 8 * wave + 4 * k + (c >> 2);
            f32x4 sa[4]; s_scores(kf, q0[k], q1[k], cst, cbs, BT, hd, tt, j, q, 0.f, sa);
            float tm, ls; s_softmax<true>(sa, tm, ls);
            const bf16x8 p0 = pack8(sa[0][0], sa[0][1], sa[0][2], sa[0][3], sa[1][0], sa[1][1], sa[1][2], sa[1][3]), p1 = pack8(sa[2][0], sa[2][1], sa[2][2], sa[2][3], sa[3][0], sa[3][1], sa[3][2], sa[3][3]);
            f32x4 ob[4];
#pragma unroll
            for (int dt = 0; dt < 4; ++dt) { ob[dt] = (f32x4){0.f, 0.f, 0.f, 0.f}; ob[dt] = MFMA16(vf[dt * 2], p0, ob[dt]); ob[dt] = MFMA16(vf[dt * 2 + 1], p1, ob[dt]); }
            s_merge(st[k], tm, ls, ob); } }
}
__device__ __forceinline__ void attn_stageC_merge(const AttnPtrs& P, int lane, int wave, int tile0, int g, LAS unsigned char* lds, const unsigned char* slab, SState (&st)[2]) {
    const int T = tile0 >> 6, c = lane & 15, q = lane >> 4, hd = c & 3, hs = g * 4 + hd;
#pragma unroll
    for (int k = 0; k < 2; ++k) { const int tok = 8 * wave + 4 * k + (c >> 2), tt = tile0 + tok;
        if (T > 15) {
#pragma unroll
            for (int b0 = 0; b0 < 13; b0 += 13) {
                f32x2 mlv[13]; v4u ow[13][2];
#pragma unroll
                for (int bb = 0; bb < 13; ++bb) if (b0 + bb < 13) { const int sl = tok * 13 + b0 + bb;
                    mlv[bb] = *(const f32x2*)(slab + PML_OFF + (size_t)(sl * 4 + hd) * 8);
                    const unsigned char* po = slab + ((size_t)(sl * 4 + hd) * 64 + 16 * q) * 2; ow[bb][0] = *(const v4u*)po; ow[bb][1] = *(const v4u*)(po + 16); }
#pragma unroll
                for (int bb = 0; bb < 13; ++bb) if (b0 + bb < 13) { f32x4 ob[4];
                    ob[0] = (f32x4){bflo(ow[bb][0].x), bfhi(ow[bb][0].x), bflo(ow[bb][0].y), bfhi(ow[bb][0].y)}; ob[1] = (f32x4){bflo(ow[bb][0].z), bfhi(ow[bb][0].z), bflo(ow[bb][0].w), bfhi(ow[bb][0].w)};
                    ob[2] = (f32x4){bflo(ow[bb][1].x), bfhi(ow[bb][1].x), bflo(ow[bb][1].y), bfhi(ow[bb][1].y)}; ob[3] = (f32x4){bflo(ow[bb][1].z), bfhi(ow[bb][1].z), bflo(ow[bb][1].w), bfhi(ow[bb][1].w)};
                    s_merge(st[k], mlv[bb].x, mlv[bb].y, ob); } } }
        const float g1 = bf2f(P.GN[(size_t)tt * 32 + hs * 3 + 1]) / fmaxf(st[k].L, 1e-30f);
        LAS unsigned char* park = lds + AT_PARK + ((tok * 4 + hd) * 64 + 4 * q) * 2;
#pragma unroll
        for (int dt = 0; dt < 4; ++dt) { const unsigned long long w = *(const LAS unsigned long long*)(park + dt * 32); const unsigned lo = (unsigned)w, hw = (unsigned)(w >> 32);
            const unsigned o0 = cvt_pk_bf16(bflo(lo) + g1 * st[k].O[dt][0], bfhi(lo) + g1 * st[k].O[dt][1]), o1 = cvt_pk_bf16(bflo(hw) + g1 * st[k].O[dt][2], bfhi(hw) + g1 * st[k].O[dt][3]);
            *(LAS unsigned long long*)(park + dt * 32) = (unsigned long long)o0 | ((unsigned long long)o1 << 32); } }
    LDS_WAIT();
#pragma unroll
    for (int e = 0; e < 4; ++e) { const int idx = lane + 64 * e, tokl = idx >> 5, piece = idx & 31;
        *(v4u*)((unsigned char*)P.O + (size_t)(tile0 + 8 * wave + tokl) * 1024 + g * 512 + piece * 16) = *(const LAS v4u*)(lds + AT_PARK + (8 * wave + tokl) * 512 + piece * 16); }
    LDS_WAIT();
}
__device__ __forceinline__ void attn_tile(const Frame& F, unsigned char* ws, const float* pbias, int tile, int g, unsigned soff) {
    int lane = F.lane; asm volatile("" : "+v"(lane));
    const int wave = F.wave, tile0 = tile * 64, T = tile; LAS unsigned char* lds = F.lds;
    if (F.tid < 256) ((LAS unsigned*)(lds + AT_CNT))[F.tid] = 0u;
    {   LAS float* BT = (LAS float*)(lds + AT_BT);
        for (int i = F.tid; i < 4 * 256; i += NWAVES * 64) { const int hh = i >> 8, d = 191 - (i & 255); float v = -1e30f;
            if (d >= 0) { const int dd = min(d, 127); int bk = dd; if (dd >= 16) { bk = 16 + (int)(logf((float)dd * (1.0f / 16.0f)) / 2.0794415416798357f * 16.0f); if (bk > 31) bk = 31; }
                v = pbias[bk * 8 + g * 4 + hh] * 1.4426950408889634f; }
            BT[i] = v; } }
    __syncthreads();
    AttnPtrs P;
    {   const bf16* KVH = (const bf16*)(ws + WS_KVH);
        P.Q = (const bf16*)(ws + WS_Q); P.KCB = (const bf16*)(ws + WS_KCB) + (size_t)g * 1024 * 64; P.VTC = (const bf16x8*)(ws + WS_VTC) + (size_t)g * 32 * 4 * 64;
        P.KW = KVH + (size_t)(8 + g) * S * 64; P.VTW = (const bf16x8*)(ws + WS_VTW) + (size_t)g * 512 * 4 * 64; P.GN = (const bf16*)(ws + WS_GN);
        P.KS = nullptr; P.VTS = nullptr; P.O = nullptr; }
    attn_stageA(P, lane, wave, tile0, g, lds);
    __syncthreads();
    unsigned char* ws2 = ws;
    {   const bf16* KVH = (const bf16*)(ws2 + WS_KVH);
        P.Q = (const bf16*)(ws2 + WS_Q); P.KS = KVH + (size_t)(4 + g) * S * 64; P.VTS = (const bf16x8*)(ws2 + WS_VTS) + (size_t)g * 256 * 8 * 64; P.GN = (const bf16*)(ws2 + WS_GN); P.O = (bf16*)(ws2 + WS_O);
        P.KCB = nullptr; P.VTC = nullptr; P.KW = nullptr; P.VTW = nullptr; }
    unsigned char* slab = ((blockIdx.x < 128) ? (unsigned char*)F.out : ws2 + WS_PSLAB) + soff;
    if (T > 15) {
        LAS unsigned* cnt = (LAS unsigned*)(lds + AT_CNT); LAS unsigned short* list = (LAS unsigned short*)(lds + AT_LIST); const LAS int* sel = (const LAS int*)(lds + AT_SEL);
        const int tok = F.tid >> 3;
        v4u qv[4];
#pragma unroll
        for (int e = 0; e < 4; ++e) { const int idx = F.tid + 512 * e, row = idx >> 3, piece = idx & 7; qv[e] = *(const v4u*)((const unsigned char*)P.Q + (size_t)(tile0 + (row >> 2)) * 1024 + g * 512 + (row & 3) * 128 + piece * 16); }
#pragma unroll
        for (int e = 0; e < 2; ++e) { const int b = (F.tid & 7) * 2 + e;
            if (b >= 3) { const int j = sel[tok * 16 + b]; const unsigned pos = __hip_atomic_fetch_add(&cnt[j], 1u, __ATOMIC_RELAXED, __HIP_MEMORY_SCOPE_WORKGROUP); list[j * 64 + pos] = (unsigned short)(tok * 13 + b - 3); } }
#pragma unroll
        for (int e = 0; e < 4; ++e) { const int idx = F.tid + 512 * e, row = idx >> 3, piece = idx & 7; *(LAS v4u*)(lds + AT_SC + row * 128 + ((piece ^ (row & 7)) << 4)) = qv[e]; }
        {   v4u fk[3], fv[3];
#pragma unroll
            for (int e = 0; e < 3; ++e) { const int j = e == 0 ? 0 : (e == 1 ? T - 1 : T); fk[e] = *(const v4u*)((const unsigned char*)P.KS + (size_t)j * 8192 + F.tid * 16); fv[e] = *(const v4u*)((const unsigned char*)P.VTS + (size_t)j * 8192 + F.tid * 16); }
            const int row = F.tid >> 3, piece = F.tid & 7;
#pragma unroll
            for (int e = 0; e < 3; ++e) { LAS unsigned char* fb = lds + (e == 2 ? AT_TILE : AT_SC + 32768 + 16384 * e); *(LAS v4u*)(fb + row * 128 + ((piece ^ (row & 7)) << 4)) = fk[e]; *(LAS v4u*)(fb + 8192 + F.tid * 16) = fv[e]; } }
        __syncthreads(); }
    SState st[2];
    if (T > 15) { attn_stageC_forced_lds(P, lane, wave, tile0, g, lds, st);
        if (lane < 16) {
#pragma unroll
            for (int k = 0; k < 2; ++k) ((LAS float*)(lds + AT_SC + 65536))[(8 * wave + 4 * k + (lane >> 2)) * 4 + (lane & 3)] = st[k].M; }
        __syncthreads(); }
    else attn_stageC_forced(P, lane, wave, tile0, g, lds, st);
    attn_stageB(P, lane, wave, tile0, g, lds, slab);
    asm volatile("s_waitcnt vmcnt(0)" ::: "memory");
    __syncthreads();
    __builtin_amdgcn_fence(__ATOMIC_ACQUIRE, "agent");
    attn_stageC_merge(P, lane, wave, tile0, g, lds, slab, st);
    __syncthreads();
}

#define XB_TMO      128
#define XB_XCNT(j)  (256  + 64 * (j))
#define XB_XSUB(j)  (1280 + 64 * (j))
#define XB_XGEN(j)  (2304 + 64 * (j))
#define XB_TOP      3328
#define XB_TOPGEN   3392
#define XCD_BAR_WORDS 3456
#define XB_SPIN_CAP (1u << 22)
__device__ __forceinline__ unsigned xb_ld(unsigned* p)              { return __hip_atomic_load(p, __ATOMIC_RELAXED, __HIP_MEMORY_SCOPE_AGENT); }
__device__ __forceinline__ unsigned xb_add(unsigned* p, unsigned v) { return __hip_atomic_fetch_add(p, v, __ATOMIC_RELAXED, __HIP_MEMORY_SCOPE_AGENT); }
__device__ __forceinline__ unsigned xb_xcc_id() { return (unsigned)__builtin_amdgcn_s_getreg((3 << 11) | 20) & 0xFu; }
#define XB_SPIN(cond, bar) do { unsigned _sp = 0; while (cond) { __builtin_amdgcn_s_sleep(1); \
    if ((++_sp & 255u) == 0u) { if (xb_ld(&(bar)[XB_TMO])) break; if (_sp > XB_SPIN_CAP) { atomicAdd(&(bar)[XB_TMO], 1u); break; } } } } while (0)
struct XcdBarrier { unsigned* bar; unsigned x; volatile LAS unsigned* st; };
__device__ __forceinline__ XcdBarrier xcd_barrier_post(unsigned* bar, volatile LAS unsigned* st) {
    XcdBarrier b; b.bar = bar; b.x = xb_xcc_id(); b.st = st;
    if (threadIdx.x == 0) (void)xb_add(&bar[XB_XCNT(b.x)], 1u);
    return b;
}
__device__ __forceinline__ void xcd_barrier_complete(unsigned* bar, unsigned x, unsigned& nloc, unsigned& nx) {
    const unsigned G = gridDim.x * gridDim.y * gridDim.z;
    unsigned sum, cnt, mine, sp = 0u;
    for (;;) {
        sum = 0u; cnt = 0u; mine = 0u;
#pragma unroll
        for (unsigned j = 0; j < 16; ++j) { const unsigned c = xb_ld(&bar[XB_XCNT(j)]); sum += c; cnt += (c > 0u) ? 1u : 0u; mine = (j == x) ? c : mine; }
        if (sum == G) break;
        __builtin_amdgcn_s_sleep(1);
        if ((++sp & 255u) == 0u) { if (xb_ld(&bar[XB_TMO])) break; if (sp > XB_SPIN_CAP) { atomicAdd(&bar[XB_TMO], 1u); break; } }
    }
    nloc = mine > 0u ? mine : 1u; nx = cnt > 0u ? cnt : 1u;
}
__device__ __forceinline__ void xcd_barrier(const XcdBarrier& b) {
    asm volatile("s_waitcnt vmcnt(0)" ::: "memory");
    __syncthreads();
    if (threadIdx.x == 0) {
        unsigned* bar = b.bar;
        __builtin_amdgcn_s_waitcnt(0);
        unsigned nloc = b.st[0], nx = b.st[1];
        if (nloc == 0u) { xcd_barrier_complete(bar, b.x, nloc, nx); b.st[0] = nloc; b.st[1] = nx; }
        const unsigned old = xb_add(&bar[XB_XSUB(b.x)], 1u);
        const unsigned gen = old / nloc;
        if (old + 1u == (gen + 1u) * nloc) {
            __builtin_amdgcn_fence(__ATOMIC_RELEASE, "agent");
            asm volatile("s_waitcnt vmcnt(0)" ::: "memory");
            const unsigned og = xb_add(&bar[XB_TOP], 1u);
            const unsigned tg = og / nx;
            if (og + 1u == (tg + 1u) * nx) xb_add(&bar[XB_TOPGEN], 1u);
            else XB_SPIN(xb_ld(&bar[XB_TOPGEN]) == tg, bar);
            __builtin_amdgcn_fence(__ATOMIC_ACQUIRE, "agent");
            xb_add(&bar[XB_XGEN(b.x)], 1u);
            asm volatile("s_waitcnt vmcnt(0)" ::: "memory");
        } else {
            XB_SPIN(xb_ld(&bar[XB_XGEN(b.x)]) == gen, bar);
            __builtin_amdgcn_fence(__ATOMIC_ACQUIRE, "agent");
            asm volatile("s_waitcnt vmcnt(0)" ::: "memory");
        }
    }
    __syncthreads();
}

struct EpiResFinal {
    static constexpr bool PERM = false;
    const float* base; float* out; const float* gain; float* RS; unsigned* ctl; LAS float* part;
    __device__ __forceinline__ void operator()(f32x4 (&acc)[2][2][4][2], const pg8::Unit& u, int wr, int wc, int fr, int fq) const {
        using namespace pg8;
        const int row0 = u.pm * BM + wr * 64 + fr, col0 = u.pn * BM + wc * 32 + 4 * fq;
#pragma unroll
        for (int ai = 0; ai < 2; ++ai)
#pragma unroll
            for (int m = 0; m < 4; ++m) { const size_t off = (size_t)(row0 + ai * HALF + m * 16) * 1024 + col0; float ss = 0.f;
#pragma unroll
                for (int bj = 0; bj < 2; ++bj)
#pragma unroll
                    for (int n = 0; n < 2; ++n) { const f32x4 b = *(const f32x4*)(base + off + bj * HALF + n * 16); acc[ai][bj][m][n] += b; const f32x4 x2 = acc[ai][bj][m][n];
                        ss += (x2[0] * x2[0] + x2[1] * x2[1]) + (x2[2] * x2[2] + x2[3] * x2[3]); }
                ss += __shfl_xor(ss, 16); ss += __shfl_xor(ss, 32);
                if (fq == 0) part[(ai * HALF + wr * 64 + m * 16 + fr) * 4 + wc] = ss; }
        asm volatile("s_waitcnt lgkmcnt(0)" ::: "memory"); __builtin_amdgcn_s_barrier(); asm volatile("" ::: "memory");
        if (threadIdx.x < 256) { const f32x4 p = *(const LAS f32x4*)(part + threadIdx.x * 4); __hip_atomic_store(&RS[(size_t)(u.pm * BM + threadIdx.x) * 4 + u.pn], (p[0] + p[1]) + (p[2] + p[3]), __ATOMIC_RELAXED, __HIP_MEMORY_SCOPE_AGENT); }
        asm volatile("s_waitcnt vmcnt(0)" ::: "memory"); __builtin_amdgcn_s_barrier();
        if (threadIdx.x == 0) { xb_add(&ctl[3840 + u.pm], 1u); XB_SPIN(xb_ld(&ctl[3840 + u.pm]) < 4u, ctl); }
        asm volatile("s_waitcnt vmcnt(0) lgkmcnt(0)" ::: "memory"); __builtin_amdgcn_s_barrier(); asm volatile("" ::: "memory");
#pragma unroll
        for (int ai = 0; ai < 2; ++ai)
#pragma unroll
            for (int m = 0; m < 4; ++m) { const int row = row0 + ai * HALF + m * 16; const size_t off = (size_t)row * 1024 + col0;
                float rs[4];
#pragma unroll
                for (int k = 0; k < 4; ++k) rs[k] = __hip_atomic_load(&RS[(size_t)row * 4 + k], __ATOMIC_RELAXED, __HIP_MEMORY_SCOPE_AGENT);
                const float rstd = 1.0f / sqrtf(((rs[0] + rs[1]) + (rs[2] + rs[3])) * (1.f / 1024.f) + 1e-6f);
#pragma unroll
                for (int bj = 0; bj < 2; ++bj)
#pragma unroll
                    for (int n = 0; n < 2; ++n) { const f32x4 gq = *(const f32x4*)(gain + col0 + bj * HALF + n * 16); *(f32x4*)(out + off + bj * HALF + n * 16) = acc[ai][bj][m][n] * rstd * gq; } }
    }
};

__global__ void __launch_bounds__(NWAVES * 64, 2) mk_fwd(Args args) {
    extern __shared__ __attribute__((aligned(16))) unsigned char lds_raw[];
    Frame F;
    F.lds = (LAS unsigned char*)lds_raw;
#define REFRESH() do { int t_ = threadIdx.x; asm volatile("" : "+v"(t_)); F.tid = t_; F.lane = t_ & 63; F.wave = __builtin_amdgcn_readfirstlane(t_ >> 6); F.gw = blockIdx.x * NWAVES + F.wave; } while (0)
    F.G = gridDim.x; F.ngw = F.G * NWAVES; REFRESH();
    F.out = args.out; F.ws = args.ws;
    const int lo = args.ph_lo, hi = args.ph_hi;
#define IN(k) (lo <= (k) && (k) < hi)
#ifndef USE_CG_SYNC
#define USE_CG_SYNC 0
#endif
    volatile LAS unsigned* bst = (volatile LAS unsigned*)(F.lds + LDS_BYTES - 64);
    if (F.tid < 16) bst[F.tid] = 0u;
    __syncthreads();
    XcdBarrier gbar; gbar.bar = (unsigned*)(F.ws + WS_CTL); gbar.x = 0; gbar.st = bst;
    if (!USE_CG_SYNC && hi - lo > 1) gbar = xcd_barrier_post((unsigned*)(F.ws + WS_CTL), bst);
#define SEAM(k) do { if (IN(k) && IN((k) + 1)) { if (USE_CG_SYNC) cg::this_grid().sync(); else xcd_barrier(gbar); } } while (0)
    unsigned char* ws = F.ws;
    if (IN(0)) { REFRESH(); p0_prologue(F, args); }
    SEAM(0);
    if (IN(1)) { REFRESH();
        pg8::Gemm g{(const bf16*)(ws + WS_XN), (const bf16*)(ws + WS_WIN), S, NPJ, 1024, 1024}; pg8::StaticOrder So; So.init(S, NPJ, F.G, (int)blockIdx.x);
        EpiProj E{(bf16*)(ws + WS_U), (bf16*)(ws + WS_Q), (bf16*)(ws + WS_KVH), (bf16*)(ws + WS_G), (bf16*)(ws + WS_GN)};
        pg8::gemm_phase<EpiProj, pg8::StaticOrder>(F.lds, g, So, E);
    }
    SEAM(1);
    if (IN(2)) { REFRESH();
        for (int u = F.gw; u < 64 * 32; u += F.ngw) s5_unit<false>(F, args, u >> 5, u & 31, F.lds + F.wave * 16384, F.lds + 131072 + F.wave * 2048);
        if (blockIdx.x == F.G - 1) { const float* pp = (const float*)(ws + WS_TAB + TAB_POSB) + (F.tid >> 8) * 64 * 256 + (F.tid & 255); float a = 0.f;
#pragma unroll 16
            for (int p = 0; p < 64; ++p) a += pp[p * 256];
            ((float*)(ws + WS_TAB + TAB_POSBS))[F.tid] = a; }
        __syncthreads();
        pg8::Gemm g{(const bf16*)(ws + WS_KVH), (const bf16*)(ws + WS_WC1), 4096, 1024, 1024 / CMP_KS, 1024}; pg8::CmpOrder So{F.G, (int)blockIdx.x, CMP_KS};
        EpiCmp E{F.out};
        pg8::gemm_phase<EpiCmp, pg8::CmpOrder>(F.lds, g, So, E);
    }
    SEAM(2);
    if (IN(3)) { REFRESH();
        for (int u = F.gw; u < 64 * 32; u += F.ngw) s5_unit<true>(F, args, u >> 5, u & 31, F.lds + F.wave * 16384, F.lds + 131072 + F.wave * 2048);
        __syncthreads();
        {   LAS f32x4* wd = (LAS f32x4*)(F.lds + 8 * 2048);
            for (int e = F.tid; e < 256 * 64 / 4; e += NWAVES * 64) { wd[e] = ((const f32x4*)args.in[16])[e]; wd[256 * 64 / 4 + e] = ((const f32x4*)args.in[18])[e]; } }
        __syncthreads();
        for (int u = F.gw; u < 4 * 1024; u += F.ngw) { const int kvg = u >> 10, n = u & 1023; cmp_l2_unit(F, args, kvg >> 1, kvg & 1, n, (LAS float*)(F.lds + F.wave * 2048), (const LAS float*)(F.lds + 8 * 2048) + (kvg >> 1) * 256 * 64); }
        __syncthreads();
        for (int u = F.gw; u < 2 * 512; u += F.ngw) vtw_item(F, u >> 9, u & 511, (LAS unsigned short*)(F.lds + 81920 + F.wave * 8192));
        for (int u = F.gw; u < 2 * 256; u += F.ngw) vts_item(F, u >> 8, u & 255, (LAS unsigned short*)(F.lds + 81920 + F.wave * 8192));
    }
    SEAM(3);
    if (IN(4)) { REFRESH();
        for (int u = blockIdx.x; u < 256; u += F.G) {
#pragma unroll 1
            for (int g = 0; g < 2; ++g) { const int ta = ((u & 7) << 5) | (u >> 3);
                const int tile = g ? 255 - ta : ta;
                const unsigned soff = (unsigned)__builtin_amdgcn_readfirstlane((int)((blockIdx.x & 127u) * (unsigned)PSLAB));
                attn_tile(F, ws, args.in[19], tile, g, soff); } }
    }
    SEAM(4);
    if (IN(5)) { REFRESH();
        pg8::Gemm g{(const bf16*)(ws + WS_Z), (const bf16*)(ws + WS_WGLU), S, 512, 512, 512}; pg8::StaticOrder So; So.init(S, 512, F.G, (int)blockIdx.x);
        EpiGlu E{(const bf16*)(ws + WS_Z), (bf16*)(ws + WS_ZG)};
        pg8::gemm_phase<EpiGlu, pg8::StaticOrder>(F.lds, g, So, E);
    }
    SEAM(5);
    if (IN(6)) { REFRESH();
        pg8::TwoSegOrder So; So.init(S, 1024, F.G, (int)blockIdx.x);
        pg8::Gemm g{(const bf16*)(ws + WS_ZG), (const bf16*)(ws + WS_WA), S, 1024, 512, 512, (const bf16*)(ws + WS_O), (const bf16*)(ws + WS_WB)}; EpiMix2 E{(const bf16*)(ws + WS_G), (bf16*)(ws + WS_MIX)};
        pg8::gemm_phase<EpiMix2, pg8::TwoSegOrder>(F.lds, g, So, E);
    }
    SEAM(6);
    if (IN(7)) { REFRESH();
        pg8::Gemm g{(const bf16*)(ws + WS_MIX), (const bf16*)(ws + WS_WOUT), S, 1024, 1024, 1024}; pg8::StaticOrder So; So.init(S, 1024, F.G, (int)blockIdx.x);
        EpiResNorm E{args.in[0], F.out, (bf16*)(ws + WS_XN), (float*)(ws + WS_SSP), (LAS float*)(F.lds + pg8::STAGE_BYTES)};
        pg8::gemm_phase<EpiResNorm, pg8::StaticOrder>(F.lds, g, So, E);
    }
    SEAM(7);
    if (IN(9)) { REFRESH();
        pg8::Gemm g{(const bf16*)(ws + WS_XN), (const bf16*)(ws + WS_WGU), S, 2 * DFF, 1024, 1024}; pg8::StaticOrder So; So.init(S, 2 * DFF, F.G, (int)blockIdx.x);
        EpiFfn E{(bf16*)(ws + WS_H), (const float*)(ws + WS_SSP)};
        pg8::gemm_phase<EpiFfn, pg8::StaticOrder>(F.lds, g, So, E);
    }
    SEAM(9);
    const bool fuse_final = (F.G == 256) && IN(10) && IN(11);
    if (IN(10)) { REFRESH();
        pg8::Gemm g{(const bf16*)(ws + WS_H), (const bf16*)(ws + WS_WD), S, 1024, DFF, DFF}; pg8::StaticOrder So; So.init(S, 1024, F.G, (int)blockIdx.x);
        if (fuse_final) { EpiResFinal E{F.out, F.out, args.in[26], (float*)(ws + WS_SSP), (unsigned*)(ws + WS_CTL), (LAS float*)(F.lds + pg8::STAGE_BYTES)}; pg8::gemm_phase<EpiResFinal, pg8::StaticOrder>(F.lds, g, So, E); }
        else { EpiRes E{F.out, F.out}; pg8::gemm_phase<EpiRes, pg8::StaticOrder>(F.lds, g, So, E); }
    }
    if (!fuse_final) {
    SEAM(10);
    if (IN(11)) { REFRESH(); for (int m = F.gw; m < S; m += F.ngw) rms_row_f32(F.out + (size_t)m * DM, args.in[26], F.lane); }
    }
#undef IN
#undef SEAM
}

extern "C" void kernel_launch(void* const* d_in, const int* in_sizes, int n_in, void* d_out, int out_size, void* d_ws, size_t ws_size, hipStream_t stream) {
    static int grid = 0;
    if (grid == 0) {
        if (n_in != 27 || out_size != S * DM || ws_size < WS_END) { fprintf(stderr, "kernel_launch: unexpected shapes (n_in %d out %d ws %zu)\n", n_in, out_size, ws_size); grid = -1; return; }
        int dev = 0, cus = 0, per_cu = 0;
        if (hipGetDevice(&dev) != hipSuccess || hipDeviceGetAttribute(&cus, hipDeviceAttributeMultiprocessorCount, dev) != hipSuccess) { grid = -1; return; }
        if (hipFuncSetAttribute((const void*)mk_fwd, hipFuncAttributeMaxDynamicSharedMemorySize, LDS_BYTES) != hipSuccess) { fprintf(stderr, "kernel_launch: hipFuncSetAttribute failed\n"); grid = -1; return; }
        if (hipOccupancyMaxActiveBlocksPerMultiprocessor(&per_cu, (const void*)mk_fwd, NWAVES * 64, LDS_BYTES) != hipSuccess || per_cu < 1) { fprintf(stderr, "kernel_launch: occupancy query says %d\n", per_cu); per_cu = 1; }
        (void)hipGetLastError();
        grid = cus * (per_cu < 1 ? 1 : 1);
    }
    if (grid < 0) return;
    if (hipMemsetAsync((char*)d_ws + WS_CTL, 0, 16384, stream) != hipSuccess) { fprintf(stderr, "kernel_launch: hipMemsetAsync failed\n"); return; }
    Args a{};
    for (int i = 0; i < 27; ++i) a.in[i] = (const float*)d_in[i];
    a.out = (float*)d_out; a.ws = (unsigned char*)d_ws;
    if (MK_N_LAUNCHES == 1) {
        a.ph_lo = 0; a.ph_hi = NPH;
        void* kargs[] = {&a};
        hipError_t e = hipLaunchCooperativeKernel((const void*)mk_fwd, dim3(grid), dim3(NWAVES * 64), kargs, LDS_BYTES, stream);
        if (e != hipSuccess) fprintf(stderr, "kernel_launch: cooperative launch failed: %s (grid %d)\n", hipGetErrorString(e), grid);
    } else {
        for (int ph = 0; ph < NPH; ++ph) { a.ph_lo = ph; a.ph_hi = ph + 1; hipLaunchKernelGGL(mk_fwd, dim3(grid), dim3(NWAVES * 64), LDS_BYTES, stream, a); }
    }
}
```

Before: 989.8 us.

## Defer weight transposes, pre-tile selected K, rework top-k and merge in attention

Several ideas land together. Transposing the later-phase weights is moved out of the prologue into idle blocks during the attention phase (when the grid is 256 blocks), and SEAM(4) is dropped so that work overlaps attention. V/K transposes are moved into phase 2 on spare blocks, and a new pre-tiled K layout for the selected branch (KTS) gives coalesced fragment loads. Top-k selection switches to packed int keys in LDS with a max reduction, the stage-C merge is rewritten to use LDS partials, and the ds_add and fences are relaxed. Dropping a grid barrier and reusing the WS_KTS address at 4 MiB (which overlaps the WIN region) carries correctness risk.

```diff
diff --git a/kernel.hip b/kernel.hip
--- a/kernel.hip
+++ b/kernel.hip
@@ -167,6 +167,7 @@
 constexpr size_t WS_MIX = 84 * MiB;
 constexpr size_t WS_H = 100 * MiB;
 constexpr size_t WS_VTW = 189 * MiB;
+constexpr size_t WS_KTS = 4 * MiB;
 constexpr size_t WS_VTS = 193 * MiB;
 constexpr size_t WS_KCB = 197 * MiB;
 constexpr size_t WS_VTC = 197 * MiB + 512 * 1024;
@@ -427,7 +428,27 @@
         v4u o; o.x = pk2(v[0], v[1]); o.y = pk2(v[2], v[3]); o.z = pk2(v[4], v[5]); o.w = pk2(v[6], v[7]);
         ((v4u*)(F.ws + WS_TAB + TAB_CF))[(g * 4 + ks) * 64 + lane] = o; }
 }
-__device__ __forceinline__ void p0_prologue(const Frame& F, const Args& args) {
+constexpr int TR_I1 = 16 * 56, TR_I2 = 16 * 64, TR_I3 = 16, TR_IGLU = 8 * 16, TR_IUP = 8 * 32, TR_IOUT = 16 * 32, TR_IFF = 16 * 88, TR_IDN = 44 * 32, TR_ICM = 16 * 8;
+constexpr int TR_NITEMS0 = TR_I1 + TR_I2 + TR_I3 + 4 * TR_ICM + TR_IGLU;
+constexpr int TR_NITEMS = TR_NITEMS0 + 2 * TR_IUP + TR_IOUT + 2 * TR_IFF + TR_IDN;
+__device__ __forceinline__ TrDesc tr_desc(const Args& args, unsigned char* ws, int it) {
+    bf16* WIN = (bf16*)(ws + WS_WIN); bf16* WGU = (bf16*)(ws + WS_WGU); bf16* WD = (bf16*)(ws + WS_WD); bf16* WOUT = (bf16*)(ws + WS_WOUT);
+    bf16* WA = (bf16*)(ws + WS_WA); bf16* WB = (bf16*)(ws + WS_WB); bf16* WGLU = (bf16*)(ws + WS_WGLU); bf16* WC1 = (bf16*)(ws + WS_WC1);
+    int r = it;
+    if (r < TR_I1) return TrDesc{args.in[2], WIN, INC, 1792, 1024, 32 * (r % 56), r / 56, r % 56, nullptr}; r -= TR_I1;
+    if (r < TR_I2) return TrDesc{args.in[2] + 1816, WIN, INC, 2048, 1024, 1792 + 32 * (r % 64), r / 64, r % 64, nullptr}; r -= TR_I2;
+    if (r < TR_I3) return TrDesc{args.in[2] + 1792, WIN, INC, 24, 1024, 3840, r, 0, nullptr}; r -= TR_I3;
+    if (r < 4 * TR_ICM) { const int q = r / TR_ICM, rr = r % TR_ICM;
+        return TrDesc{((q >> 1) ? args.in[17] : args.in[15]) + (size_t)(q & 1) * 1024 * 256, WC1, 256, 256, 1024, q * 256 + 32 * (rr % 8), rr / 8, rr % 8, nullptr}; } r -= 4 * TR_ICM;
+    if (r < TR_IGLU) return TrDesc{args.in[11], WGLU, 512, 512, 512, 32 * (r % 16), r / 16, r % 16, nullptr}; r -= TR_IGLU;
+    if (r < TR_IUP) return TrDesc{args.in[12], WA, 1024, 1024, 512, 32 * (r % 32), r / 32, r % 32, nullptr}; r -= TR_IUP;
+    if (r < TR_IUP) return TrDesc{args.in[20], WB, 1024, 1024, 512, 32 * (r % 32), r / 32, r % 32, nullptr}; r -= TR_IUP;
+    if (r < TR_IOUT) return TrDesc{args.in[21], WOUT, 1024, 1024, 1024, 32 * (r % 32), r / 32, r % 32, nullptr}; r -= TR_IOUT;
+    if (r < TR_IFF) { const int nb = r % 88; return TrDesc{args.in[23], WGU, DFF, DFF, 1024, (nb >> 2) * 256 + (nb & 3) * 32, r / 88, nb, args.in[22]}; } r -= TR_IFF;
+    if (r < TR_IFF) { const int nb = r % 88; return TrDesc{args.in[24], WGU, DFF, DFF, 1024, (nb >> 2) * 256 + (nb & 3) * 32 + 128, r / 88, nb, args.in[22]}; } r -= TR_IFF;
+    return TrDesc{args.in[25], WD, 1024, 1024, DFF, 32 * (r % 32), r / 32, r % 32, nullptr};
+}
+__device__ __forceinline__ void p0_prologue(const Frame& F, const Args& args, bool defer) {
     LAS float* scr = (LAS float*)(F.lds + F.wave * 16384);
     const int gw = F.gw, NGW = F.ngw, lane = F.lane;
     if (F.wave == 0 && blockIdx.x < 192) s5_tables(F, args, (int)blockIdx.x & 31, (int)blockIdx.x >> 5);
@@ -442,30 +463,12 @@
     }
     { v4u* z = (v4u*)(F.ws + WS_WIN + (size_t)3872 * 1024 * 2); const int n16 = 224 * 1024 * 2 / 16;
       for (int i = blockIdx.x * 512 + F.tid; i < n16; i += F.G * 512) z[i] = (v4u){0u, 0u, 0u, 0u}; }
-    bf16* WIN = (bf16*)(F.ws + WS_WIN); bf16* WGU = (bf16*)(F.ws + WS_WGU); bf16* WD = (bf16*)(F.ws + WS_WD); bf16* WOUT = (bf16*)(F.ws + WS_WOUT);
-    bf16* WA = (bf16*)(F.ws + WS_WA); bf16* WB = (bf16*)(F.ws + WS_WB); bf16* WGLU = (bf16*)(F.ws + WS_WGLU); bf16* WC1 = (bf16*)(F.ws + WS_WC1);
-    constexpr int I1 = 16 * 56, I2 = 16 * 64, I3 = 16, IGLU = 8 * 16, IUP = 8 * 32, IOUT = 16 * 32, IFF = 16 * 88, IDN = 44 * 32, ICM = 16 * 8;
-    constexpr int NITEMS = I1 + I2 + I3 + IGLU + 2 * IUP + IOUT + 2 * IFF + IDN + 4 * ICM;
-    auto desc = [&](int it) -> TrDesc {
-        int r = it;
-        if (r < I1) return TrDesc{args.in[2], WIN, INC, 1792, 1024, 32 * (r % 56), r / 56, r % 56, nullptr}; r -= I1;
-        if (r < I2) return TrDesc{args.in[2] + 1816, WIN, INC, 2048, 1024, 1792 + 32 * (r % 64), r / 64, r % 64, nullptr}; r -= I2;
-        if (r < I3) return TrDesc{args.in[2] + 1792, WIN, INC, 24, 1024, 3840, r, 0, nullptr}; r -= I3;
-        if (r < IGLU) return TrDesc{args.in[11], WGLU, 512, 512, 512, 32 * (r % 16), r / 16, r % 16, nullptr}; r -= IGLU;
-        if (r < IUP) return TrDesc{args.in[12], WA, 1024, 1024, 512, 32 * (r % 32), r / 32, r % 32, nullptr}; r -= IUP;
-        if (r < IUP) return TrDesc{args.in[20], WB, 1024, 1024, 512, 32 * (r % 32), r / 32, r % 32, nullptr}; r -= IUP;
-        if (r < IOUT) return TrDesc{args.in[21], WOUT, 1024, 1024, 1024, 32 * (r % 32), r / 32, r % 32, nullptr}; r -= IOUT;
-        if (r < IFF) { const int nb = r % 88; return TrDesc{args.in[23], WGU, DFF, DFF, 1024, (nb >> 2) * 256 + (nb & 3) * 32, r / 88, nb, args.in[22]}; } r -= IFF;
-        if (r < IFF) { const int nb = r % 88; return TrDesc{args.in[24], WGU, DFF, DFF, 1024, (nb >> 2) * 256 + (nb & 3) * 32 + 128, r / 88, nb, args.in[22]}; } r -= IFF;
-        if (r < IDN) return TrDesc{args.in[25], WD, 1024, 1024, DFF, 32 * (r % 32), r / 32, r % 32, nullptr}; r -= IDN;
-        const int q = r / ICM, rr = r % ICM;
-        return TrDesc{((q >> 1) ? args.in[17] : args.in[15]) + (size_t)(q & 1) * 1024 * 256, WC1, 256, 256, 1024, q * 256 + 32 * (rr % 8), rr / 8, rr % 8, nullptr};
-    };
-    if (gw < NITEMS) {
-        TrDesc dc = desc(gw); float vc[32]; tr_load(dc, vc, lane);
+    const int n_p0 = defer ? TR_NITEMS0 : TR_NITEMS;
+    if (gw < n_p0) {
+        TrDesc dc = tr_desc(args, F.ws, gw); float vc[32]; tr_load(dc, vc, lane);
 #pragma unroll 1
-        for (int it = gw; it < NITEMS; it += NGW) {
-            const bool more = it + NGW < NITEMS; TrDesc dn = desc(more ? it + NGW : it); float vn[32]; tr_load(dn, vn, lane);
+        for (int it = gw; it < n_p0; it += NGW) {
+            const bool more = it + NGW < n_p0; TrDesc dn = tr_desc(args, F.ws, more ? it + NGW : it); float vn[32]; tr_load(dn, vn, lane);
             tr_finish(dc, vc, scr, lane);
             dc = dn;
 #pragma unroll
@@ -571,6 +574,14 @@
             for (int jj = 0; jj < 4; ++jj) { const unsigned a = tl[krow(sx, hi, 2 * jj) * 64 + 32 * d0 + (lane & 31)], b = tl[krow(sx, hi, 2 * jj + 1) * 64 + 32 * d0 + (lane & 31)]; w[jj] = a | (b << 16); }
             ((v4u*)(F.ws + WS_VTW))[(((size_t)(g * 512 + grp) * 2 + d0) * 2 + sx) * 64 + lane] = (v4u){w[0], w[1], w[2], w[3]}; }
     LDS_WAIT();
+}
+__device__ __forceinline__ void kts_item(const Frame& F, int g, int blk) {
+    const int lane = F.lane; const bf16* K = (const bf16*)(F.ws + WS_KVH) + (size_t)(4 + g) * S * 64 + (size_t)(64 * blk + (lane & 15)) * 64 + 8 * (lane >> 4);
+    v4u t[8];
+#pragma unroll
+    for (int e = 0; e < 8; ++e) t[e] = *(const v4u*)(K + (size_t)(e >> 1) * 16 * 64 + 32 * (e & 1));
+#pragma unroll
+    for (int e = 0; e < 8; ++e) ((v4u*)(F.ws + WS_KTS))[((size_t)(g * 256 + blk) * 8 + e) * 64 + lane] = t[e];
 }
 __device__ __forceinline__ int kap(int ks, int q, int j) { return 16 * (2 * ks + (j >> 2)) + 4 * q + (j & 3); }
 __device__ __forceinline__ void vts_item(const Frame& F, int g, int blk, LAS unsigned short* tl) {
@@ -621,7 +632,8 @@
 #define MFMA16(a, b, c) __builtin_amdgcn_mfma_f32_16x16x32_bf16((a), (b), (c), 0, 0, 0)
 #define DPPI(x, ctrl) __builtin_amdgcn_update_dpp(0, (x), (ctrl), 0xF, 0xF, false)
 
-struct AttnPtrs { const bf16* Q; const bf16* KCB; const bf16x8* VTC; const bf16* KW; const bf16x8* VTW; const bf16* KS; const bf16x8* VTS; const bf16* GN; bf16* O; };
+typedef int v4i __attribute__((ext_vector_type(4)));
+struct AttnPtrs { const bf16* Q; const bf16* KCB; const bf16x8* VTC; const bf16* KW; const bf16x8* VTW; const bf16* KS; const bf16x8* VTS; const bf16* GN; bf16* O; const bf16x8* KTS; };
 
 __device__ __forceinline__ void attn_stageA(const AttnPtrs& P, int lane, int wave, int tile0, int g, LAS unsigned char* lds) {
     const int hi = lane >> 5, c32 = lane & 31, ti = c32 >> 2, hr = c32 & 3, h = g * 4 + hr, t0 = tile0 + 8 * wave, t = t0 + ti;
@@ -732,20 +744,31 @@
     {   const int cur = tile0 >> 6, i = lane >> 3, s8 = lane & 7;
         if (cur + 1 <= 16) { for (int e = lane; e < 8 * 16; e += 64) sel[e] = e & 15; }
         else {
-            float sv[32];
-#pragma unroll
-            for (int k = 0; k < 32; ++k) { const int j = s8 + 8 * k; sv[k] = (j >= 1 && j <= cur - 2) ? scores[i * SCS + j] : -3e38f; }
+            LAS int* krow = (LAS int*)scores + i * SCS + 32 * s8;
+            {   v4i kk[8];
+#pragma unroll
+                for (int e = 0; e < 8; ++e) kk[e] = *(const LAS v4i*)(krow + 4 * e);
+#pragma unroll
+                for (int e = 0; e < 8; ++e)
+#pragma unroll
+                    for (int x = 0; x < 4; ++x) { const int j = 32 * s8 + 4 * e + x; kk[e][x] = (j >= 1 && j <= cur - 2) ? ((kk[e][x] & ~255) | (255 - j)) : -1; }
+#pragma unroll
+                for (int e = 0; e < 8; ++e) *(LAS v4i*)(krow + 4 * e) = kk[e]; }
             if (s8 == 0) { sel[i * 16 + 0] = 0; sel[i * 16 + 1] = cur - 1; sel[i * 16 + 2] = cur; }
+#pragma unroll 1
             for (int it = 3; it < 16; ++it) {
-                float bv = sv[0]; int bj = s8;
-#pragma unroll
-                for (int k = 1; k < 32; ++k) if (sv[k] > bv) { bv = sv[k]; bj = s8 + 8 * k; }
-#define SEL_STEP(ctrl) { const float ov = __int_as_float(DPPI(__float_as_int(bv), ctrl)); const int oj = DPPI(bj, ctrl); if (ov > bv || (ov == bv && oj < bj)) { bv = ov; bj = oj; } }
-                SEL_STEP(0xB1) SEL_STEP(0x4E) SEL_STEP(0x141)
-#undef SEL_STEP
+                v4i kk[8];
+#pragma unroll
+                for (int e = 0; e < 8; ++e) kk[e] = *(const LAS v4i*)(krow + 4 * e);
+                int m = kk[0][0];
+#pragma unroll
+                for (int e = 0; e < 8; ++e)
+#pragma unroll
+                    for (int x = 0; x < 4; ++x) m = max(m, kk[e][x]);
+                m = max(m, DPPI(m, 0xB1)); m = max(m, DPPI(m, 0x4E)); m = max(m, DPPI(m, 0x141));
+                const int bj = 255 - (m & 255);
                 if (s8 == 0) sel[i * 16 + it] = bj;
-#pragma unroll
-                for (int k = 0; k < 32; ++k) if (bj == s8 + 8 * k) sv[k] = -3e38f;
+                if ((bj >> 5) == s8) ((LAS int*)scores)[i * SCS + bj] = -1;
             }
         }
     }
@@ -780,6 +803,11 @@
     const bf16* kp = P.KS + (size_t)(64 * j + (lane & 15)) * 64 + 8 * (lane >> 4);
 #pragma unroll
     for (int mt = 0; mt < 4; ++mt) { kf[mt * 2] = *(const bf16x8*)(kp + (size_t)mt * 16 * 64); kf[mt * 2 + 1] = *(const bf16x8*)(kp + (size_t)mt * 16 * 64 + 32); }
+}
+__device__ __forceinline__ void load_kfs(const AttnPtrs& P, int lane, int j, bf16x8 (&kf)[8]) {
+    const bf16x8* kt = P.KTS + (size_t)j * 8 * 64 + lane;
+#pragma unroll
+    for (int e = 0; e < 8; ++e) kf[e] = kt[e * 64];
 }
 __device__ __forceinline__ void load_vf(const AttnPtrs& P, int lane, int j, bf16x8 (&vf)[8]) {
     const bf16x8* vt = P.VTS + (size_t)j * 8 * 64 + lane;
@@ -813,12 +841,12 @@
         if (second || !__any(!(ls < 1e30f))) break;
         second = true; }
     const bf16x8 p0 = pack8(sa[0][0], sa[0][1], sa[0][2], sa[0][3], sa[1][0], sa[1][1], sa[1][2], sa[1][3]), p1 = pack8(sa[2][0], sa[2][1], sa[2][2], sa[2][3], sa[3][0], sa[3][1], sa[3][2], sa[3][3]);
-    unsigned char* po = slab + ((size_t)(sl * 4 + hd) * 64 + 16 * q) * 2;
+    unsigned char* po = slab + ((size_t)(sl * 4 + hd) * 64 + 8 * q) * 2;
     unsigned pw[8];
 #pragma unroll
     for (int dt = 0; dt < 4; ++dt) { f32x4 oa = {0.f, 0.f, 0.f, 0.f}; oa = MFMA16(vf[dt * 2], p0, oa); oa = MFMA16(vf[dt * 2 + 1], p1, oa); pw[2 * dt] = cvt_pk_bf16(oa[0], oa[1]); pw[2 * dt + 1] = cvt_pk_bf16(oa[2], oa[3]); }
-    if (valid) { *(v4u*)po = (v4u){pw[0], pw[1], pw[2], pw[3]}; *(v4u*)(po + 16) = (v4u){pw[4], pw[5], pw[6], pw[7]}; }
-    if (valid && q == 0) *(f32x2*)(slab + PML_OFF + (size_t)(sl * 4 + hd) * 8) = (f32x2){tm, ls};
+    if (valid) { *(v4u*)po = (v4u){pw[0], pw[1], pw[2], pw[3]}; *(v4u*)(po + 64) = (v4u){pw[4], pw[5], pw[6], pw[7]}; }
+    if (valid && q == 0) *(LAS f32x2*)(qt + 32768 + (sl * 4 + hd) * 8) = (f32x2){tm, ls};
 }
 __device__ __forceinline__ void attn_stageB(const AttnPtrs& P, int lane, int wave, int tile0, int g, LAS unsigned char* lds, unsigned char* slab) {
     const int T = tile0 >> 6, c = lane & 15, q = lane >> 4, hd = c & 3, hs = g * 4 + hd;
@@ -826,20 +854,21 @@
     LAS unsigned* cnt = (LAS unsigned*)(lds + AT_CNT); const LAS unsigned short* list = (const LAS unsigned short*)(lds + AT_LIST); const LAS float* BT = (const LAS float*)(lds + AT_BT);
     const LAS unsigned char* qt = lds + AT_SC;
     const float cbs = BT[hd * 256 + 64];
-#define GRAB_ISSUE(tv) { tv = 0; if (lane == 0) tv = (int)__hip_atomic_fetch_add(&cnt[0], 1u, __ATOMIC_RELAXED, __HIP_MEMORY_SCOPE_WORKGROUP); }
-#define GRAB_TAKE(tv, jv, nv) { jv = (int)__builtin_amdgcn_readfirstlane(tv) + 1; nv = 0; if (jv <= T - 2) nv = (int)__builtin_amdgcn_readfirstlane((int)cnt[jv]); }
+    const unsigned cnt0a = (unsigned)(__UINTPTR_TYPE__)cnt; const unsigned one0 = lane == 0 ? 1u : 0u;
+#define GRAB_ISSUE(tv) { tv = 0; if (lane == 0) asm volatile("ds_add_rtn_u32 %0, %1, %2" : "=v"(tv) : "v"(cnt0a), "v"(one0) : "memory"); }
+#define GRAB_TAKE(tv, jv, nv) { asm volatile("s_waitcnt lgkmcnt(0)" : "+v"(tv) :: "memory"); jv = (int)__builtin_amdgcn_readfirstlane(tv) + 1; nv = 0; if (jv <= T - 2) nv = (int)__builtin_amdgcn_readfirstlane((int)cnt[jv]); }
     bf16x8 KA[8], VA[8], KB[8], VB[8];
     int jc, nc, jn, nn;
     { int t0_, t1_; GRAB_ISSUE(t0_) GRAB_ISSUE(t1_) GRAB_TAKE(t0_, jc, nc) if (jc > T - 2) return; GRAB_TAKE(t1_, jn, nn) }
-    load_kf(P, lane, jc, KA); load_vf(P, lane, jc, VA);
-    load_kf(P, lane, min(jn, T - 2), KB); load_vf(P, lane, min(jn, T - 2), VB);
+    load_kfs(P, lane, jc, KA); load_vf(P, lane, jc, VA);
+    load_kfs(P, lane, min(jn, T - 2), KB); load_vf(P, lane, min(jn, T - 2), VB);
 #define BSTEP(KX, VX) { int t2_; GRAB_ISSUE(t2_) \
         { const bool cst = (jc <= T - 3);        \
           if (nc > 0) s_chunk(KX, VX, jc, 0, nc, cst, cbs, BT, list, qt, slab, tile0, c, q, hd, hs); \
           if (nc > 4) s_chunk(KX, VX, jc, 1, nc, cst, cbs, BT, list, qt, slab, tile0, c, q, hd, hs); \
           if (nc > 8) { _Pragma("unroll 1") for (int ch = 2; 4 * ch < nc; ++ch) s_chunk(KX, VX, jc, ch, nc, cst, cbs, BT, list, qt, slab, tile0, c, q, hd, hs); } } \
         int j2_, n2_; GRAB_TAKE(t2_, j2_, n2_) \
-        load_kf(P, lane, min(j2_, T - 2), KX); load_vf(P, lane, min(j2_, T - 2), VX); \
+        load_kfs(P, lane, min(j2_, T - 2), KX); load_vf(P, lane, min(j2_, T - 2), VX); \
         jc = jn; nc = nn; jn = j2_; nn = n2_; }
     do { BSTEP(KA, VA) BSTEP(KB, VB) } while (jc <= T - 2);
 #undef BSTEP
@@ -910,28 +939,50 @@
             s_merge(st[k], tm, ls, ob); } }
 }
 __device__ __forceinline__ void attn_stageC_merge(const AttnPtrs& P, int lane, int wave, int tile0, int g, LAS unsigned char* lds, const unsigned char* slab, SState (&st)[2]) {
-    const int T = tile0 >> 6, c = lane & 15, q = lane >> 4, hd = c & 3, hs = g * 4 + hd;
-#pragma unroll
-    for (int k = 0; k < 2; ++k) { const int tok = 8 * wave + 4 * k + (c >> 2), tt = tile0 + tok;
-        if (T > 15) {
-#pragma unroll
-            for (int b0 = 0; b0 < 13; b0 += 13) {
-                f32x2 mlv[13]; v4u ow[13][2];
-#pragma unroll
-                for (int bb = 0; bb < 13; ++bb) if (b0 + bb < 13) { const int sl = tok * 13 + b0 + bb;
-                    mlv[bb] = *(const f32x2*)(slab + PML_OFF + (size_t)(sl * 4 + hd) * 8);
-                    const unsigned char* po = slab + ((size_t)(sl * 4 + hd) * 64 + 16 * q) * 2; ow[bb][0] = *(const v4u*)po; ow[bb][1] = *(const v4u*)(po + 16); }
-#pragma unroll
-                for (int bb = 0; bb < 13; ++bb) if (b0 + bb < 13) { f32x4 ob[4];
-                    ob[0] = (f32x4){bflo(ow[bb][0].x), bfhi(ow[bb][0].x), bflo(ow[bb][0].y), bfhi(ow[bb][0].y)}; ob[1] = (f32x4){bflo(ow[bb][0].z), bfhi(ow[bb][0].z), bflo(ow[bb][0].w), bfhi(ow[bb][0].w)};
-                    ob[2] = (f32x4){bflo(ow[bb][1].x), bfhi(ow[bb][1].x), bflo(ow[bb][1].y), bfhi(ow[bb][1].y)}; ob[3] = (f32x4){bflo(ow[bb][1].z), bfhi(ow[bb][1].z), bflo(ow[bb][1].w), bfhi(ow[bb][1].w)};
-                    s_merge(st[k], mlv[bb].x, mlv[bb].y, ob); } } }
-        const float g1 = bf2f(P.GN[(size_t)tt * 32 + hs * 3 + 1]) / fmaxf(st[k].L, 1e-30f);
-        LAS unsigned char* park = lds + AT_PARK + ((tok * 4 + hd) * 64 + 4 * q) * 2;
-#pragma unroll
-        for (int dt = 0; dt < 4; ++dt) { const unsigned long long w = *(const LAS unsigned long long*)(park + dt * 32); const unsigned lo = (unsigned)w, hw = (unsigned)(w >> 32);
-            const unsigned o0 = cvt_pk_bf16(bflo(lo) + g1 * st[k].O[dt][0], bfhi(lo) + g1 * st[k].O[dt][1]), o1 = cvt_pk_bf16(bflo(hw) + g1 * st[k].O[dt][2], bfhi(hw) + g1 * st[k].O[dt][3]);
-            *(LAS unsigned long long*)(park + dt * 32) = (unsigned long long)o0 | ((unsigned long long)o1 << 32); } }
+    const int T = tile0 >> 6;
+    LAS unsigned char* sv = lds + (wave < 4 ? AT_SC + wave * 8192 : AT_LIST + (wave - 4) * 8192);
+    LAS float* stl = (LAS float*)(lds + AT_SC + 66560);
+    {   const int c = lane & 15, q = lane >> 4, hd = c & 3;
+#pragma unroll
+        for (int k = 0; k < 2; ++k) { const int tokl = 4 * k + (c >> 2); LAS unsigned char* base = sv + (tokl * 4 + hd) * 256;
+#pragma unroll
+            for (int dt = 0; dt < 4; ++dt) *(LAS f32x4*)(base + ((dt >> 1) * 4 + q) * 32 + (dt & 1) * 16) = st[k].O[dt];
+            if (q == 0) stl[(8 * wave + tokl) * 4 + hd] = st[k].L; } }
+    LDS_WAIT();
+    const int ts = lane >> 5, hd = (lane >> 3) & 3, p = lane & 7, hs = g * 4 + hd;
+    const LAS float* mrefp = (const LAS float*)(lds + AT_SC + 65536);
+#pragma unroll 1
+    for (int h2 = 0; h2 < 2; ++h2) {
+        v4u ow[2][13]; float gq[2];
+#pragma unroll
+        for (int u = 0; u < 2; ++u) { const int tok = 8 * wave + 2 * (2 * h2 + u) + ts; gq[u] = bf2f(P.GN[(size_t)(tile0 + tok) * 32 + hs * 3 + 1]);
+            if (T > 15) {
+#pragma unroll
+                for (int b = 0; b < 13; ++b) { const int sl = tok * 13 + b; ow[u][b] = *(const v4u*)(slab + (size_t)(sl * 4 + hd) * 128 + p * 16); } } }
+#pragma unroll
+        for (int u = 0; u < 2; ++u) { const int tokl = 2 * (2 * h2 + u) + ts, tok = 8 * wave + tokl, r = tok * 4 + hd;
+            float M = 0.f, L = 0.f, acc[8];
+#pragma unroll
+            for (int i = 0; i < 8; ++i) acc[i] = 0.f;
+            if (T > 15) { M = mrefp[r];
+#pragma unroll
+                for (int b = 0; b < 13; ++b) { const v4u w = ow[u][b]; const float o[8] = {bflo(w.x), bfhi(w.x), bflo(w.y), bfhi(w.y), bflo(w.z), bfhi(w.z), bflo(w.w), bfhi(w.w)};
+                    const f32x2 mlv = *(const LAS f32x2*)(lds + AT_SC + 32768 + ((tok * 13 + b) * 4 + hd) * 8); const float m = mlv.x, l = mlv.y;
+                    if (__all(m == M)) { L += l;
+#pragma unroll
+                        for (int i = 0; i < 8; ++i) acc[i] += o[i]; }
+                    else { const float mn = fmaxf(M, m), a0 = __builtin_amdgcn_exp2f(M - mn), a1 = __builtin_amdgcn_exp2f(m - mn); L = L * a0 + l * a1; M = mn;
+#pragma unroll
+                        for (int i = 0; i < 8; ++i) acc[i] = acc[i] * a0 + o[i] * a1; } } }
+            const f32x4 s0 = *(const LAS f32x4*)(sv + (tokl * 4 + hd) * 256 + p * 32), s1 = *(const LAS f32x4*)(sv + (tokl * 4 + hd) * 256 + p * 32 + 16);
+            const float ast = (T > 15) ? __builtin_amdgcn_exp2f(mrefp[r] - M) : 1.0f, Lt = L + stl[r] * ast;
+            const float g1 = gq[u] / fmaxf(Lt, 1e-30f);
+            const float O[8] = {acc[0] + s0[0] * ast, acc[1] + s0[1] * ast, acc[2] + s0[2] * ast, acc[3] + s0[3] * ast, acc[4] + s1[0] * ast, acc[5] + s1[1] * ast, acc[6] + s1[2] * ast, acc[7] + s1[3] * ast};
+            LAS unsigned char* park = lds + AT_PARK + ((tok * 4 + hd) * 64 + 32 * (p >> 2) + 4 * (p & 3)) * 2;
+#pragma unroll
+            for (int x = 0; x < 2; ++x) { const unsigned long long w = *(const LAS unsigned long long*)(park + x * 32); const unsigned lo = (unsigned)w, hw = (unsigned)(w >> 32);
+                const unsigned o0 = cvt_pk_bf16(bflo(lo) + g1 * O[4 * x], bfhi(lo) + g1 * O[4 * x + 1]), o1 = cvt_pk_bf16(bflo(hw) + g1 * O[4 * x + 2], bfhi(hw) + g1 * O[4 * x + 3]);
+                *(LAS unsigned long long*)(park + x * 32) = (unsigned long long)o0 | ((unsigned long long)o1 << 32); } } }
     LDS_WAIT();
 #pragma unroll
     for (int e = 0; e < 4; ++e) { const int idx = lane + 64 * e, tokl = idx >> 5, piece = idx & 31;
@@ -952,12 +1003,12 @@
     {   const bf16* KVH = (const bf16*)(ws + WS_KVH);
         P.Q = (const bf16*)(ws + WS_Q); P.KCB = (const bf16*)(ws + WS_KCB) + (size_t)g * 1024 * 64; P.VTC = (const bf16x8*)(ws + WS_VTC) + (size_t)g * 32 * 4 * 64;
         P.KW = KVH + (size_t)(8 + g) * S * 64; P.VTW = (const bf16x8*)(ws + WS_VTW) + (size_t)g * 512 * 4 * 64; P.GN = (const bf16*)(ws + WS_GN);
-        P.KS = nullptr; P.VTS = nullptr; P.O = nullptr; }
+        P.KS = nullptr; P.VTS = nullptr; P.O = nullptr; P.KTS = nullptr; }
     attn_stageA(P, lane, wave, tile0, g, lds);
     __syncthreads();
     unsigned char* ws2 = ws;
     {   const bf16* KVH = (const bf16*)(ws2 + WS_KVH);
-        P.Q = (const bf16*)(ws2 + WS_Q); P.KS = KVH + (size_t)(4 + g) * S * 64; P.VTS = (const bf16x8*)(ws2 + WS_VTS) + (size_t)g * 256 * 8 * 64; P.GN = (const bf16*)(ws2 + WS_GN); P.O = (bf16*)(ws2 + WS_O);
+        P.Q = (const bf16*)(ws2 + WS_Q); P.KS = KVH + (size_t)(4 + g) * S * 64; P.VTS = (const bf16x8*)(ws2 + WS_VTS) + (size_t)g * 256 * 8 * 64; P.KTS = (const bf16x8*)(ws2 + WS_KTS) + (size_t)g * 256 * 8 * 64; P.GN = (const bf16*)(ws2 + WS_GN); P.O = (bf16*)(ws2 + WS_O);
         P.KCB = nullptr; P.VTC = nullptr; P.KW = nullptr; P.VTW = nullptr; }
     unsigned char* slab = ((blockIdx.x < 128) ? (unsigned char*)F.out : ws2 + WS_PSLAB) + soff;
     if (T > 15) {
@@ -988,7 +1039,7 @@
     attn_stageB(P, lane, wave, tile0, g, lds, slab);
     asm volatile("s_waitcnt vmcnt(0)" ::: "memory");
     __syncthreads();
-    __builtin_amdgcn_fence(__ATOMIC_ACQUIRE, "agent");
+    __builtin_amdgcn_fence(__ATOMIC_ACQUIRE, "workgroup");
     attn_stageC_merge(P, lane, wave, tile0, g, lds, slab, st);
     __syncthreads();
 }
@@ -1046,8 +1097,8 @@
             xb_add(&bar[XB_XGEN(b.x)], 1u);
             asm volatile("s_waitcnt vmcnt(0)" ::: "memory");
         } else {
+            __builtin_amdgcn_fence(__ATOMIC_ACQUIRE, "agent");
             XB_SPIN(xb_ld(&bar[XB_XGEN(b.x)]) == gen, bar);
-            __builtin_amdgcn_fence(__ATOMIC_ACQUIRE, "agent");
             asm volatile("s_waitcnt vmcnt(0)" ::: "memory");
         }
     }
@@ -1110,7 +1161,8 @@
     if (!USE_CG_SYNC && hi - lo > 1) gbar = xcd_barrier_post((unsigned*)(F.ws + WS_CTL), bst);
 #define SEAM(k) do { if (IN(k) && IN((k) + 1)) { if (USE_CG_SYNC) cg::this_grid().sync(); else xcd_barrier(gbar); } } while (0)
     unsigned char* ws = F.ws;
-    if (IN(0)) { REFRESH(); p0_prologue(F, args); }
+    const bool tr_defer = (F.G == 256) && IN(0) && IN(4) && IN(5);
+    if (IN(0)) { REFRESH(); p0_prologue(F, args, tr_defer); }
     SEAM(0);
     if (IN(1)) { REFRESH();
         pg8::Gemm g{(const bf16*)(ws + WS_XN), (const bf16*)(ws + WS_WIN), S, NPJ, 1024, 1024}; pg8::StaticOrder So; So.init(S, NPJ, F.G, (int)blockIdx.x);
@@ -1118,8 +1170,15 @@
         pg8::gemm_phase<EpiProj, pg8::StaticOrder>(F.lds, g, So, E);
     }
     SEAM(1);
+    const bool vt_in_p2 = (F.G >= 32 * CMP_KS + 64) && IN(2) && IN(3);
     if (IN(2)) { REFRESH();
         for (int u = F.gw; u < 64 * 32; u += F.ngw) s5_unit<false>(F, args, u >> 5, u & 31, F.lds + F.wave * 16384, F.lds + 131072 + F.wave * 2048);
+        if (vt_in_p2 && (int)blockIdx.x >= 32 * CMP_KS) {
+            __syncthreads();
+            const int w0 = F.gw - 32 * CMP_KS * NWAVES, nw = (F.G - 32 * CMP_KS) * NWAVES;
+            for (int u = w0; u < 2 * 512; u += nw) vtw_item(F, u >> 9, u & 511, (LAS unsigned short*)(F.lds + 81920 + F.wave * 8192));
+            for (int u = w0; u < 2 * 256; u += nw) vts_item(F, u >> 8, u & 255, (LAS unsigned short*)(F.lds + 81920 + F.wave * 8192));
+            for (int u = w0; u < 2 * 256; u += nw) kts_item(F, u >> 8, u & 255); }
         if (blockIdx.x == F.G - 1) { const float* pp = (const float*)(ws + WS_TAB + TAB_POSB) + (F.tid >> 8) * 64 * 256 + (F.tid & 255); float a = 0.f;
 #pragma unroll 16
             for (int p = 0; p < 64; ++p) a += pp[p * 256];
@@ -1138,8 +1197,10 @@
         __syncthreads();
         for (int u = F.gw; u < 4 * 1024; u += F.ngw) { const int kvg = u >> 10, n = u & 1023; cmp_l2_unit(F, args, kvg >> 1, kvg & 1, n, (LAS float*)(F.lds + F.wave * 2048), (const LAS float*)(F.lds + 8 * 2048) + (kvg >> 1) * 256 * 64); }
         __syncthreads();
-        for (int u = F.gw; u < 2 * 512; u += F.ngw) vtw_item(F, u >> 9, u & 511, (LAS unsigned short*)(F.lds + 81920 + F.wave * 8192));
-        for (int u = F.gw; u < 2 * 256; u += F.ngw) vts_item(F, u >> 8, u & 255, (LAS unsigned short*)(F.lds + 81920 + F.wave * 8192));
+        if (!vt_in_p2) {
+            for (int u = F.gw; u < 2 * 512; u += F.ngw) vtw_item(F, u >> 9, u & 511, (LAS unsigned short*)(F.lds + 81920 + F.wave * 8192));
+            for (int u = F.gw; u < 2 * 256; u += F.ngw) vts_item(F, u >> 8, u & 255, (LAS unsigned short*)(F.lds + 81920 + F.wave * 8192));
+            for (int u = F.gw; u < 2 * 256; u += F.ngw) kts_item(F, u >> 8, u & 255); }
     }
     SEAM(3);
     if (IN(4)) { REFRESH();
@@ -1150,7 +1211,18 @@
                 const unsigned soff = (unsigned)__builtin_amdgcn_readfirstlane((int)((blockIdx.x & 127u) * (unsigned)PSLAB));
                 attn_tile(F, ws, args.in[19], tile, g, soff); } }
     }
-    SEAM(4);
+    if (tr_defer && blockIdx.x >= 128) { REFRESH();
+        LAS float* scr = (LAS float*)(F.lds + F.wave * 16384); const int w0 = F.gw - 128 * NWAVES, nw = 128 * NWAVES;
+        if (TR_NITEMS0 + w0 < TR_NITEMS) {
+            TrDesc da = tr_desc(args, ws, TR_NITEMS0 + w0), db = da; float va[32], vb[32]; tr_load(da, va, F.lane);
+#pragma unroll 1
+            for (int it = TR_NITEMS0 + w0; ; it += 2 * nw) {
+                const bool hb = it + nw < TR_NITEMS; if (hb) { db = tr_desc(args, ws, it + nw); tr_load(db, vb, F.lane); }
+                tr_finish(da, va, scr, F.lane);
+                if (!hb) break;
+                const bool ha = it + 2 * nw < TR_NITEMS; if (ha) { da = tr_desc(args, ws, it + 2 * nw); tr_load(da, va, F.lane); }
+                tr_finish(db, vb, scr, F.lane);
+                if (!ha) break; } } }
     if (IN(5)) { REFRESH();
         pg8::Gemm g{(const bf16*)(ws + WS_Z), (const bf16*)(ws + WS_WGLU), S, 512, 512, 512}; pg8::StaticOrder So; So.init(S, 512, F.G, (int)blockIdx.x);
         EpiGlu E{(const bf16*)(ws + WS_Z), (bf16*)(ws + WS_ZG)};
```

Result: faster. 896.2 us (-9.5%).
